# Performance work log

Hardware: AMD Instinct MI355X
Metric: run time of the kernel (lower is better)

Reference implementation:

```python
"""Hybrid diffusion / flow-matching backbone: DEPTH layers of a parallel-head-group trunk.

Each layer has two sub-layers, both with sandwich RMSNorm and adaLN modulation:
  1. token mixing: ONE combined input projection whose columns are split into
     (a) a grouped-query attention head group (per-head RMS-normalised q/k, 2-D axial
         rotary over the latent grid, bidirectional, swept in 128-query blocks) and
     (b) an FNet Fourier head group (real part of the 2-D DFT over (positions,
         group channels) per channel group, then a per-group linear map);
     each group output is RMS-normalised, the groups are concatenated, and ONE
     output projection maps back to D_MODEL.
  2. channel mixing: gated MLP with a centred width-3 depthwise convolution over
     positions on the gate branch before GELU (ConvGLU / MixFFN style).
Context tokens form an un-noised prefix that runs through the SAME weights,
modulated by c_ctx instead of c; they read only context tokens, latent tokens
read all context tokens plus all latent tokens.

Inputs:  x (BATCH, SEQ, D_MODEL), c (BATCH, D_MODEL), ctx (BATCH, CTX_LEN, D_MODEL),
         c_ctx (D_MODEL,), plus per-layer stacked weights (leading axis DEPTH).
Output:  latent stream (BATCH, SEQ, D_MODEL).
"""
import jax, jax.numpy as jnp
from jax import lax

D_MODEL = 2048
BATCH = 8
SEQ = 2048
DEPTH = 2

GRID_W = 64
CTX_LEN = 256
MIX_WIDTH = D_MODEL
ATTN_WIDTH = MIX_WIDTH // 2
FOURIER_WIDTH = MIX_WIDTH - ATTN_WIDTH
HEAD_DIM = 128
N_Q_HEADS = ATTN_WIDTH // HEAD_DIM
N_KV_HEADS = max(1, N_Q_HEADS // 4)
Q_PER_KV = N_Q_HEADS // N_KV_HEADS
FOURIER_GROUP = 128
N_FOURIER_GROUPS = FOURIER_WIDTH // FOURIER_GROUP
FFN_DIM = ((8 * D_MODEL // 3 + 255) // 256) * 256
ROPE_THETA = 10000.0
Q_BLOCK = 128
EPS = 1e-6
N_MOD = 6
Q_END = N_Q_HEADS * HEAD_DIM
K_END = Q_END + N_KV_HEADS * HEAD_DIM
V_END = K_END + N_KV_HEADS * HEAD_DIM
IN_WIDTH = V_END + FOURIER_WIDTH


def rms_norm(x, g):
    xf = x.astype(jnp.float32)
    y = xf * lax.rsqrt(jnp.mean(xf * xf, axis=-1, keepdims=True) + EPS)
    return (y * g.astype(jnp.float32)).astype(x.dtype)


def modulate(x, g_pre, shift, scale):
    return rms_norm(x, g_pre) * (1 + scale) + shift


def rope_tables(n):
    """2-D axial rotary angles: first 32 pairs encode row, last 32 pairs encode column."""
    rows = n // GRID_W
    row = jnp.repeat(jnp.arange(rows), GRID_W).astype(jnp.float32)
    col = jnp.tile(jnp.arange(GRID_W), rows).astype(jnp.float32)
    n_pairs_axis = HEAD_DIM // 4
    freqs = ROPE_THETA ** (-jnp.arange(n_pairs_axis, dtype=jnp.float32) / n_pairs_axis)
    ang = jnp.concatenate([row[:, None] * freqs, col[:, None] * freqs], axis=-1)
    return jnp.cos(ang), jnp.sin(ang)


def apply_rope(x, cos, sin):
    """x: (B, N, ..., HEAD_DIM); adjacent channel pairs are rotated."""
    n = x.shape[1]
    bshape = (1, n) + (1,) * (x.ndim - 3) + (HEAD_DIM // 2,)
    c, s = cos.reshape(bshape), sin.reshape(bshape)
    xf = x.astype(jnp.float32).reshape(x.shape[:-1] + (HEAD_DIM // 2, 2))
    e, o = xf[..., 0], xf[..., 1]
    out = jnp.stack([e * c - o * s, e * s + o * c], axis=-1)
    return out.reshape(x.shape).astype(x.dtype)


def attend(q, k, v):
    """q: (B, Tq, KVH, G, hd); k, v: (B, Tk, KVH, hd) -> (B, Tq, KVH, G, hd)."""
    s = jnp.einsum('bqkgd,bskd->bkgqs', q, k).astype(jnp.float32) * (HEAD_DIM ** -0.5)
    p = jax.nn.softmax(s, axis=-1).astype(v.dtype)
    return jnp.einsum('bkgqs,bskd->bqkgd', p, v)


def latent_attention(q, k_lat, v_lat, k_ctx, v_ctx):
    """Latent queries attend in one softmax to all latent keys plus all context keys."""
    b, n = q.shape[:2]
    k_all = jnp.concatenate([k_lat, k_ctx], axis=1)
    v_all = jnp.concatenate([v_lat, v_ctx], axis=1)
    nb = n // Q_BLOCK
    qb = jnp.moveaxis(q.reshape((b, nb, Q_BLOCK) + q.shape[2:]), 1, 0)
    out = lax.map(lambda blk: attend(blk, k_all, v_all), qb)
    return jnp.moveaxis(out, 0, 1).reshape(b, n, ATTN_WIDTH)


def split_proj(p):
    b, t = p.shape[:2]
    q = p[..., :Q_END].reshape(b, t, N_KV_HEADS, Q_PER_KV, HEAD_DIM)
    k = p[..., Q_END:K_END].reshape(b, t, N_KV_HEADS, HEAD_DIM)
    v = p[..., K_END:V_END].reshape(b, t, N_KV_HEADS, HEAD_DIM)
    f = p[..., V_END:]
    return q, k, v, f


def fourier_mix(u, w_four):
    """u: (B, T, FOURIER_WIDTH). Real part of the 2-D DFT over (positions, group channels)."""
    b, t = u.shape[:2]
    g = u.reshape(b, t, N_FOURIER_GROUPS, FOURIER_GROUP).astype(jnp.float32)
    f = jnp.fft.fft2(g, axes=(1, 3), norm='ortho').real.astype(u.dtype)
    return jnp.einsum('btgc,gcd->btgd', f, w_four).reshape(b, t, FOURIER_WIDTH)


def merge_groups(attn_out, four_out, g_attn, g_four, w_out):
    y = jnp.concatenate([rms_norm(attn_out, g_attn), rms_norm(four_out, g_four)], axis=-1)
    return y @ w_out


def dwconv3(u, w, b):
    """Centred width-3 depthwise convolution over positions with zero padding."""
    up = jnp.pad(u, ((0, 0), (1, 1), (0, 0)))
    return up[:, :-2] * w[0] + up[:, 1:-1] * w[1] + up[:, 2:] * w[2] + b


def conv_glu(h, w_up, conv_w, conv_b, w_down):
    u = h @ w_up
    gate, val = u[..., :FFN_DIM], u[..., FFN_DIM:]
    return (jax.nn.gelu(dwconv3(gate, conv_w, conv_b)) * val) @ w_down


def setup_inputs(seed: int = 0) -> dict:
    key = jax.random.key(seed)
    ks = jax.random.split(key, 21)
    f32 = jnp.float32

    def nrm(k, shape, s):
        return s * jax.random.normal(k, shape, f32)

    def gain(k, shape):
        return 1.0 + 0.1 * jax.random.normal(k, shape, f32)

    return {
        "x": nrm(ks[0], (BATCH, SEQ, D_MODEL), 1.0),
        "c": nrm(ks[1], (BATCH, D_MODEL), 1.0),
        "ctx": nrm(ks[2], (BATCH, CTX_LEN, D_MODEL), 1.0),
        "c_ctx": nrm(ks[3], (D_MODEL,), 1.0),
        "w_mod": nrm(ks[4], (DEPTH, D_MODEL, N_MOD * D_MODEL), 0.5 * D_MODEL ** -0.5),
        "b_mod": nrm(ks[5], (DEPTH, N_MOD * D_MODEL), 0.02),
        "g_pre_mix": gain(ks[6], (DEPTH, D_MODEL)),
        "g_post_mix": gain(ks[7], (DEPTH, D_MODEL)),
        "g_pre_ffn": gain(ks[8], (DEPTH, D_MODEL)),
        "g_post_ffn": gain(ks[9], (DEPTH, D_MODEL)),
        "w_in": nrm(ks[10], (DEPTH, D_MODEL, IN_WIDTH), D_MODEL ** -0.5),
        "q_norm": gain(ks[11], (DEPTH, HEAD_DIM)),
        "k_norm": gain(ks[12], (DEPTH, HEAD_DIM)),
        "w_four": nrm(ks[13], (DEPTH, N_FOURIER_GROUPS, FOURIER_GROUP, FOURIER_GROUP), FOURIER_GROUP ** -0.5),
        "g_attn_out": gain(ks[14], (DEPTH, ATTN_WIDTH)),
        "g_four_out": gain(ks[15], (DEPTH, FOURIER_WIDTH)),
        "w_out": nrm(ks[16], (DEPTH, MIX_WIDTH, D_MODEL), MIX_WIDTH ** -0.5),
        "w_up": nrm(ks[17], (DEPTH, D_MODEL, 2 * FFN_DIM), D_MODEL ** -0.5),
        "conv_w": nrm(ks[18], (DEPTH, 3, FFN_DIM), 3 ** -0.5),
        "conv_b": nrm(ks[19], (DEPTH, FFN_DIM), 0.02),
        "w_down": nrm(ks[20], (DEPTH, FFN_DIM, D_MODEL), FFN_DIM ** -0.5),
    }


def reference(x, c, ctx, c_ctx, w_mod, b_mod, g_pre_mix, g_post_mix, g_pre_ffn, g_post_ffn,
              w_in, q_norm, k_norm, w_four, g_attn_out, g_four_out, w_out,
              w_up, conv_w, conv_b, w_down):
    b, n, d = x.shape
    ROWS = n // GRID_W
    cos, sin = rope_tables(ROWS * GRID_W)
    xc = ctx
    silu_c = jax.nn.silu(c)
    silu_cc = jax.nn.silu(c_ctx)

    for i in range(DEPTH):
        last = i == DEPTH - 1
        mod_l = (silu_c @ w_mod[i] + b_mod[i]).reshape(b, N_MOD, 1, d)
        mod_c = (silu_cc @ w_mod[i] + b_mod[i]).reshape(N_MOD, d)

        h_l = modulate(x, g_pre_mix[i], mod_l[:, 0], mod_l[:, 1])
        h_c = modulate(xc, g_pre_mix[i], mod_c[0], mod_c[1])

        q_l, k_l, v_l, f_l = split_proj(h_l @ w_in[i])
        q_l = apply_rope(rms_norm(q_l, q_norm[i]), cos, sin)
        k_l = apply_rope(rms_norm(k_l, k_norm[i]), cos, sin)

        if last:
            p_kv = h_c @ w_in[i][:, Q_END:V_END]
            k_c = rms_norm(p_kv[..., :K_END - Q_END].reshape(b, -1, N_KV_HEADS, HEAD_DIM), k_norm[i])
            v_c = p_kv[..., K_END - Q_END:].reshape(b, -1, N_KV_HEADS, HEAD_DIM)
        else:
            q_c, k_c, v_c, f_c = split_proj(h_c @ w_in[i])
            q_c = rms_norm(q_c, q_norm[i])
            k_c = rms_norm(k_c, k_norm[i])

        attn_l = latent_attention(q_l, k_l, v_l, k_c, v_c)
        four_l = fourier_mix(f_l, w_four[i])
        mix_l = merge_groups(attn_l, four_l, g_attn_out[i], g_four_out[i], w_out[i])
        x_new = x + mod_l[:, 2] * rms_norm(mix_l, g_post_mix[i])

        if not last:
            attn_c = attend(q_c, k_c, v_c).reshape(b, -1, ATTN_WIDTH)
            four_c = fourier_mix(f_c, w_four[i])
            mix_c = merge_groups(attn_c, four_c, g_attn_out[i], g_four_out[i], w_out[i])
            xc = xc + mod_c[2] * rms_norm(mix_c, g_post_mix[i])
        x = x_new

        h_l = modulate(x, g_pre_ffn[i], mod_l[:, 3], mod_l[:, 4])
        y_l = conv_glu(h_l, w_up[i], conv_w[i], conv_b[i], w_down[i])
        x = x + mod_l[:, 5] * rms_norm(y_l, g_post_ffn[i])
        if not last:
            h_c = modulate(xc, g_pre_ffn[i], mod_c[3], mod_c[4])
            y_c = conv_glu(h_c, w_up[i], conv_w[i], conv_b[i], w_down[i])
            xc = xc + mod_c[5] * rms_norm(y_c, g_post_ffn[i])

    return x
```

## Files before the change

kernel.hip:

```cpp
#include <hip/hip_runtime.h>
#include <hip/hip_bf16.h>
#include <hip/hip_cooperative_groups.h>
#include <cstdio>
#include <cstdint>
namespace cg = cooperative_groups;

constexpr int DM = 2048, NB = 8, SEQ = 2048, CTXL = 256, DEPTH = 2;
constexpr int ML = NB * SEQ, MC = NB * CTXL, MT = ML + MC;
constexpr int INW = 2560, QKVW = 1536, FFN = 5632, UPW = 2 * FFN, NMODC = 6 * DM;
constexpr int SKV = SEQ + CTXL;
constexpr float EPS = 1e-6f;
constexpr int NTHREADS = 512, NWAVES = 8;

#define LAS __attribute__((address_space(3)))
typedef unsigned short bf16_t;
typedef short bf16x8 __attribute__((ext_vector_type(8)));
typedef float f32x4 __attribute__((ext_vector_type(4)));
typedef float f32x2 __attribute__((ext_vector_type(2)));
typedef unsigned u32x4 __attribute__((ext_vector_type(4)));
typedef unsigned u32x2 __attribute__((ext_vector_type(2)));
using f32x16 = __attribute__((ext_vector_type(16))) float;
using s16x4 = __attribute__((ext_vector_type(4))) short;

constexpr size_t MiB = 1u << 20;
constexpr size_t WS_MOD = 1 * MiB;
constexpr size_t WS_MODP = 2 * MiB;
constexpr size_t WS_CWS = 16 * MiB;
constexpr size_t WS_D256 = 17 * MiB;
constexpr size_t WS_D2048 = 18 * MiB;
constexpr size_t WS_WIN = 34 * MiB;
constexpr size_t WS_WOUT = 54 * MiB;
constexpr size_t WS_WUP = 70 * MiB;
constexpr size_t WS_WDN = 158 * MiB;
constexpr size_t WS_XC = 202 * MiB;
constexpr size_t WS_H = 218 * MiB;
constexpr size_t WS_MIX = 290 * MiB;
constexpr size_t WS_R1 = 362 * MiB;
constexpr size_t WS_P = WS_R1;
constexpr size_t WS_QN = WS_R1 + 90 * MiB;
constexpr size_t WS_KALL = WS_R1 + 126 * MiB;
constexpr size_t WS_VALL = WS_R1 + 135 * MiB;
constexpr size_t WS_YTL = WS_R1 + 144 * MiB;
constexpr size_t WS_YTC = WS_R1 + 208 * MiB;
constexpr size_t WS_ATTO = WS_R1 + 216 * MiB;
constexpr size_t WS_FOURO = WS_R1 + 252 * MiB;
constexpr size_t WS_ZP = WS_R1 + 200 * MiB;
constexpr size_t WS_GV = WS_R1 + 207 * MiB;
constexpr size_t WS_VV = WS_R1 + 214 * MiB;
constexpr size_t WS_NYQ = 1 * MiB + 960 * 1024;
constexpr size_t WS_YPART = WS_R1 + 288 * MiB;
constexpr size_t WS_XS = WS_R1 + 320 * MiB;
constexpr size_t WS_END = WS_R1 + 396 * MiB;
constexpr int CWL_OFF = 131072 + 1024;
constexpr int QKP_OFF = CWL_OFF + 4096;
constexpr int LDS_BYTES = 131072 + 1024 + 4096 + 8192;

struct Params { const float* in[21]; float* out; unsigned char* ws; };
typedef const __attribute__((address_space(4))) Params* KP;

__device__ __forceinline__ unsigned cvt_pk_bf16(float lo, float hi) { unsigned r; asm volatile("v_cvt_pk_bf16_f32 %0, %1, %2" : "=v"(r) : "v"(lo), "v"(hi)); return r; }
__device__ __forceinline__ float bf_lo(unsigned w) { return __uint_as_float(w << 16); }
__device__ __forceinline__ float bf_hi(unsigned w) { return __uint_as_float(w & 0xffff0000u); }
__device__ __forceinline__ float wave_sum(float v) {
#pragma unroll
    for (int o = 1; o < 64; o <<= 1) v += __shfl_xor(v, o);
    return v;
}
__device__ __forceinline__ float gelu_tanh(float z) {
    const float t = z * (0.044715f * z * z + 1.f);
    const float e = __builtin_amdgcn_exp2f(t * (-2.f * 0.7978845608028654f * 1.4426950408889634f));
    return z * __builtin_amdgcn_rcpf(1.f + e);
}

namespace pg8 {
constexpr int BM = 256, BK = 64, HALF = 128, HTB = HALF * BK * 2, STAGE_BYTES = 8 * HTB, NXCD = 8, WGM = 8;
__device__ __forceinline__ int lds_byte(int r, int c) { const int st = (r >> 4) * 2 + (c >> 5), rr = r & 15, cc = c & 31, ob = rr * 64 + cc * 2; return st * 1024 + (ob ^ (((ob >> 9) & 1) << 5)); }
__device__ __forceinline__ void stage_rc(int b, int& R, int& C) { const int st = b / 1024, sb = b % 1024, swz = sb ^ (((sb >> 9) & 1) << 5); R = (st >> 1) * 16 + swz / 64; C = (st & 1) * 32 + (swz % 64) / 2; }
__device__ __forceinline__ int perm32(int rho) { const int n = rho >> 4, i = rho & 15; return 8 * (i >> 2) + 4 * n + (i & 3); }

struct Unit { int pm, pn, ks; };
struct Job {
    const bf16_t* A; const bf16_t* B; bf16_t* O;
    int lda, ldb, ldc, K, nM, nN;
    int ksplit; long ostride_ks;
    int amod, bdiv; long astride, bstride_m, bstride_n;
    int mode; float scale; bf16_t* O2;
    const float* cw; const float* cb; float* zp; float* gv; float* vv;
    const bf16_t* xs; float* outf; const float* gate; const float* gpost; float* xbuf; unsigned* pcnt;
    bf16_t* qn; bf16_t* kall; bf16_t* vall;
    __device__ __forceinline__ const char* aptr(const Unit& u) const { return (const char*)(A + (size_t)(u.pm % amod) * astride + (size_t)u.ks * K); }
    __device__ __forceinline__ const char* bptr(const Unit& u) const { return (const char*)(B + (size_t)(u.pm / bdiv) * bstride_m + (size_t)u.pn * bstride_n + (size_t)u.ks * K); }
};
struct StaticOrder {
    int nM, nN, nwg, G, c, panel;
    __device__ void init(int nM_, int nN_, int G_, int c_) { nM = nM_; nN = nN_; nwg = nM * nN; G = G_; c = c_; panel = 0; }
    __device__ bool next(int i, Unit& u) const {
        if (panel) { const int cp = (G % 8 == 0) ? (c % 8) * (G / 8) + c / 8 : c; const long Lp = (long)i * G + cp; if (Lp >= nwg) return false; u.pm = (int)(Lp / nN); u.pn = (int)(Lp % nN); u.ks = 0; return true; }
        const long L = (long)i * G + c; if (L >= nwg) return false;
        int wgid = (int)L; { const int q = nwg / NXCD, r = nwg % NXCD, xcd = wgid % NXCD, off = wgid / NXCD; wgid = (xcd < r ? xcd * (q + 1) : r * (q + 1) + (xcd - r) * q) + off; }
        const int nig = WGM * nN, gid = wgid / nig, fm = gid * WGM, gsz = (nM - fm) < WGM ? (nM - fm) : WGM;
        u.pm = fm + ((wgid % nig) % gsz); u.pn = (wgid % nig) / gsz; u.ks = 0; return true;
    }
};

__device__ __forceinline__ void epilogue(const Job& J, const f32x4 (&acc)[2][2][4][2], const Unit& u, int wr, int wc, int fr, int fq, LAS unsigned char* lds, int upar) {
    asm volatile("" : "+v"(fr), "+v"(fq));
    const float sc = J.scale;
    if (J.mode == 0 || (J.mode == 3 && u.pn >= 6)) {
        const int row0 = u.pm * BM + wr * 64 + fr, col0 = u.pn * BM + wc * 32 + 8 * fq;
#pragma unroll
        for (int ai = 0; ai < 2; ++ai)
#pragma unroll
            for (int m = 0; m < 4; ++m) { bf16_t* rowp = J.O + (size_t)u.ks * J.ostride_ks + (size_t)(row0 + ai * HALF + m * 16) * J.ldc + col0;
#pragma unroll
                for (int bj = 0; bj < 2; ++bj) { const f32x4 v0 = acc[ai][bj][m][0] * sc, v1 = acc[ai][bj][m][1] * sc;
                    u32x4 w; w.x = cvt_pk_bf16(v0[0], v0[1]); w.y = cvt_pk_bf16(v0[2], v0[3]); w.z = cvt_pk_bf16(v1[0], v1[1]); w.w = cvt_pk_bf16(v1[2], v1[3]);
                    *(u32x4*)(rowp + bj * HALF) = w; } }
    } else if (J.mode == 4) {
        const int lane = fq * 16 + fr, wid = wr * 4 + wc, rl0 = wr * 64 + fr;
        LAS float* part = (LAS float*)(lds + QKP_OFF);
        LAS float* Srs = part + 1024;
#pragma unroll
        for (int ai = 0; ai < 2; ++ai)
#pragma unroll
            for (int m = 0; m < 4; ++m) { float sq = 0.f;
#pragma unroll
                for (int bj = 0; bj < 2; ++bj)
#pragma unroll
                    for (int n = 0; n < 2; ++n) { const f32x4 a = acc[ai][bj][m][n]; sq += (a[0] * a[0] + a[1] * a[1]) + (a[2] * a[2] + a[3] * a[3]); }
                sq += __shfl_xor(sq, 16); sq += __shfl_xor(sq, 32);
                if (fq == 0) part[(rl0 + 128 * ai + 16 * m) * 4 + wc] = sq; }
        asm volatile("s_waitcnt lgkmcnt(0)" ::: "memory"); __builtin_amdgcn_s_barrier(); asm volatile("" ::: "memory");
        const int prow = wid * 32 + (lane & 31);
        if (lane < 32) { const f32x4 p4 = *(const LAS f32x4*)(part + prow * 4);
            __hip_atomic_store(J.xbuf + ((size_t)u.pm * BM + prow) * 8 + u.pn, (p4[0] + p4[1]) + (p4[2] + p4[3]), __ATOMIC_RELAXED, __HIP_MEMORY_SCOPE_AGENT); }
        asm volatile("s_waitcnt vmcnt(0)" ::: "memory");
        if (lane == 0) __hip_atomic_fetch_add(J.pcnt + 64 * u.pm, 1u, __ATOMIC_RELAXED, __HIP_MEMORY_SCOPE_AGENT);
        if (wid == 0) { unsigned sp = 0;
            while ((unsigned)__builtin_amdgcn_readfirstlane((int)__hip_atomic_load(J.pcnt + 64 * u.pm, __ATOMIC_RELAXED, __HIP_MEMORY_SCOPE_AGENT)) < 64u) { __builtin_amdgcn_s_sleep(2); if (++sp > (1u << 16)) break; }
            __builtin_amdgcn_fence(__ATOMIC_ACQUIRE, "agent"); }
        asm volatile("s_waitcnt vmcnt(0) lgkmcnt(0)" ::: "memory"); __builtin_amdgcn_s_barrier(); asm volatile("" ::: "memory");
        if (lane < 32) { const float* xb = J.xbuf + ((size_t)u.pm * BM + prow) * 8; float t = 0.f;
#pragma unroll
            for (int q = 0; q < 8; ++q) t += __hip_atomic_load(xb + q, __ATOMIC_RELAXED, __HIP_MEMORY_SCOPE_AGENT);
            Srs[prow] = __builtin_amdgcn_rsqf(t * (1.f / DM) + EPS); }
        asm volatile("s_waitcnt lgkmcnt(0)" ::: "memory"); __builtin_amdgcn_s_barrier(); asm volatile("" ::: "memory");
        const int col0 = u.pn * BM + wc * 32 + 8 * fq;
        const float* gt = J.gate + (size_t)(u.pm >> 3) * NMODC + col0; const float* gp = J.gpost + col0;
        float gg[2][8];
#pragma unroll
        for (int bj = 0; bj < 2; ++bj)
#pragma unroll
            for (int h = 0; h < 2; ++h) { const f32x4 a = *(const f32x4*)(gt + bj * HALF + 4 * h), b = *(const f32x4*)(gp + bj * HALF + 4 * h);
#pragma unroll
                for (int i = 0; i < 4; ++i) gg[bj][4 * h + i] = a[i] * b[i]; }
#pragma unroll
        for (int ai = 0; ai < 2; ++ai)
#pragma unroll
            for (int m = 0; m < 4; ++m) { const int r = rl0 + 128 * ai + 16 * m; const float rs = Srs[r]; const size_t off = ((size_t)u.pm * BM + r) * DM + col0;
#pragma unroll
                for (int bj = 0; bj < 2; ++bj) { const u32x4 xw = *(const u32x4*)(J.xs + off + bj * HALF);
                    const f32x4 a0 = acc[ai][bj][m][0], a1 = acc[ai][bj][m][1];
                    f32x4 o0, o1;
                    o0[0] = bf_lo(xw.x) + gg[bj][0] * rs * a0[0]; o0[1] = bf_hi(xw.x) + gg[bj][1] * rs * a0[1]; o0[2] = bf_lo(xw.y) + gg[bj][2] * rs * a0[2]; o0[3] = bf_hi(xw.y) + gg[bj][3] * rs * a0[3];
                    o1[0] = bf_lo(xw.z) + gg[bj][4] * rs * a1[0]; o1[1] = bf_hi(xw.z) + gg[bj][5] * rs * a1[1]; o1[2] = bf_lo(xw.w) + gg[bj][6] * rs * a1[2]; o1[3] = bf_hi(xw.w) + gg[bj][7] * rs * a1[3];
                    *(f32x4*)(J.outf + off + bj * HALF) = o0; *(f32x4*)(J.outf + off + bj * HALF + 4) = o1; }
                __builtin_amdgcn_sched_barrier(0); }
    } else if (J.mode == 3) {
        const bool lat = u.pm < 64, nrm = u.pn < 5;
        const int rl0 = wr * 64 + fr, cl = wc * 32 + 8 * fq;
        if (nrm) {
            LAS float* part = (LAS float*)(lds + QKP_OFF);
#pragma unroll
            for (int ai = 0; ai < 2; ++ai)
#pragma unroll
                for (int m = 0; m < 4; ++m)
#pragma unroll
                    for (int bj = 0; bj < 2; ++bj) { const f32x4 a = acc[ai][bj][m][0], b = acc[ai][bj][m][1];
                        float sq = (a[0] * a[0] + a[1] * a[1]) + (a[2] * a[2] + a[3] * a[3]) + (b[0] * b[0] + b[1] * b[1]) + (b[2] * b[2] + b[3] * b[3]);
                        sq += __shfl_xor(sq, 16); sq += __shfl_xor(sq, 32);
                        if (fq == 0) part[(rl0 + 128 * ai + 16 * m) * 8 + bj * 4 + wc] = sq; }
            asm volatile("s_waitcnt lgkmcnt(0)" ::: "memory"); __builtin_amdgcn_s_barrier(); asm volatile("" ::: "memory");
        }
        const LAS float* nw = (const LAS float*)(lds + CWL_OFF) + (u.pn == 4 ? 128 : 0) + cl;
        float gw[8];
        { const f32x4 a = *(const LAS f32x4*)nw, b = *(const LAS f32x4*)(nw + 4); gw[0] = a[0]; gw[1] = a[1]; gw[2] = a[2]; gw[3] = a[3]; gw[4] = b[0]; gw[5] = b[1]; gw[6] = b[2]; gw[7] = b[3]; }
        float frq[4];
#pragma unroll
        for (int i = 0; i < 4; ++i) frq[i] = __builtin_amdgcn_exp2f(-(float)((16 * wc + 4 * fq + i) & 31) * (13.287712379549449f / 32.f));
#pragma unroll
        for (int ai = 0; ai < 2; ++ai)
#pragma unroll
            for (int m = 0; m < 4; ++m) {
                const int rl = rl0 + 128 * ai + 16 * m, t = ((u.pm & 7) << 8) + rl;
                float cs[4], sn[4];
#pragma unroll
                for (int i = 0; i < 4; ++i) { cs[i] = 1.f; sn[i] = 0.f; }
                if (lat && nrm) { const float pos = (float)(wc < 2 ? (t >> 6) : (t & 63));
#pragma unroll
                    for (int i = 0; i < 4; ++i) { float rev = pos * frq[i] * 0.15915494309189535f; rev -= floorf(rev); cs[i] = __builtin_amdgcn_cosf(rev); sn[i] = __builtin_amdgcn_sinf(rev); } }
                const size_t row = (size_t)u.pm * BM + rl;
                const size_t kvrow = lat ? (size_t)(u.pm >> 3) * SKV + t : (size_t)(u.pm - 64) * SKV + SEQ + rl;
#pragma unroll
                for (int bj = 0; bj < 2; ++bj) {
                    float v[8];
#pragma unroll
                    for (int e = 0; e < 8; ++e) v[e] = acc[ai][bj][m][e >> 2][e & 3];
                    if (nrm) { const f32x4 p4 = *(const LAS f32x4*)((const LAS float*)(lds + QKP_OFF) + rl * 8 + bj * 4);
                        const float rs = __builtin_amdgcn_rsqf(((p4[0] + p4[1]) + (p4[2] + p4[3])) * (1.f / 128.f) + EPS);
#pragma unroll
                        for (int i = 0; i < 4; ++i) { const float e0 = v[2 * i] * rs * gw[2 * i], o0 = v[2 * i + 1] * rs * gw[2 * i + 1];
                            v[2 * i] = e0 * cs[i] - o0 * sn[i]; v[2 * i + 1] = e0 * sn[i] + o0 * cs[i]; } }
                    u32x4 w; w.x = cvt_pk_bf16(v[0], v[1]); w.y = cvt_pk_bf16(v[2], v[3]); w.z = cvt_pk_bf16(v[4], v[5]); w.w = cvt_pk_bf16(v[6], v[7]);
                    bf16_t* dst = u.pn < 4 ? J.qn + row * 1024 + (2 * u.pn + bj) * 128 + cl : (u.pn == 4 ? J.kall : J.vall) + kvrow * 256 + bj * 128 + cl;
                    *(u32x4*)dst = w;
                }
                __builtin_amdgcn_sched_barrier(0);
            }
    } else if (J.mode == 2) {
        const int colg = u.pn * 128 + wc * 32 + 8 * fq, rowb = u.pm * BM + wr * 128 + fr * 8;
        const LAS float* cwl = (const LAS float*)(lds + CWL_OFF + upar * 2048) + wc * 32 + 8 * fq;
        f32x2 w0[4], w1[4], w2[4], bb[4];
#pragma unroll
        for (int h = 0; h < 2; ++h) { const f32x4 a = *(const LAS f32x4*)(cwl + 4 * h), b = *(const LAS f32x4*)(cwl + 128 + 4 * h), c = *(const LAS f32x4*)(cwl + 256 + 4 * h), d = *(const LAS f32x4*)(cwl + 384 + 4 * h);
            w0[2 * h] = (f32x2){a[0], a[1]}; w0[2 * h + 1] = (f32x2){a[2], a[3]}; w1[2 * h] = (f32x2){b[0], b[1]}; w1[2 * h + 1] = (f32x2){b[2], b[3]};
            w2[2 * h] = (f32x2){c[0], c[1]}; w2[2 * h + 1] = (f32x2){c[2], c[3]}; bb[2 * h] = (f32x2){d[0], d[1]}; bb[2 * h + 1] = (f32x2){d[2], d[3]}; }
#define GP2(j, q) ((f32x2){acc[(j) >> 2][0][(j) & 3][(q) >> 1][((q) & 1) * 2], acc[(j) >> 2][0][(j) & 3][(q) >> 1][((q) & 1) * 2 + 1]})
#define VP2(j, q) ((f32x2){acc[(j) >> 2][1][(j) & 3][(q) >> 1][((q) & 1) * 2], acc[(j) >> 2][1][(j) & 3][(q) >> 1][((q) & 1) * 2 + 1]})
        f32x2 gprev[4], gnext[4];
#pragma unroll
        for (int q = 0; q < 4; ++q) {
            const f32x2 last = GP2(7, q), first = GP2(0, q);
            gprev[q].x = __uint_as_float((unsigned)__builtin_amdgcn_update_dpp(0, (int)__float_as_uint(last.x), 0x111, 0xf, 0xf, false));
            gprev[q].y = __uint_as_float((unsigned)__builtin_amdgcn_update_dpp(0, (int)__float_as_uint(last.y), 0x111, 0xf, 0xf, false));
            gnext[q].x = __uint_as_float((unsigned)__builtin_amdgcn_update_dpp(0, (int)__float_as_uint(first.x), 0x101, 0xf, 0xf, false));
            gnext[q].y = __uint_as_float((unsigned)__builtin_amdgcn_update_dpp(0, (int)__float_as_uint(first.y), 0x101, 0xf, 0xf, false));
        }
        bf16_t* orow = J.O + (size_t)rowb * FFN + colg;
#pragma unroll
        for (int j = 0; j < 8; ++j) {
            f32x2 z[4]; unsigned ow[4];
#pragma unroll
            for (int q = 0; q < 4; ++q) {
                const f32x2 gp = j == 0 ? gprev[q] : GP2(j == 0 ? 0 : j - 1, q);
                const f32x2 gn = j == 7 ? gnext[q] : GP2(j == 7 ? 7 : j + 1, q);
                z[q] = gp * w0[q] + (GP2(j, q) * w1[q] + (gn * w2[q] + bb[q]));
                const f32x2 zz = z[q], t = zz * (zz * zz * 0.044715f + 1.0f), ex = t * (-2.302208198f);
                f32x2 d; d.x = __builtin_amdgcn_exp2f(ex.x); d.y = __builtin_amdgcn_exp2f(ex.y); d = d + 1.0f;
                f32x2 r; r.x = __builtin_amdgcn_rcpf(d.x); r.y = __builtin_amdgcn_rcpf(d.y);
                const f32x2 a = zz * r * VP2(j, q);
                ow[q] = cvt_pk_bf16(a.x, a.y);
            }
            u32x4 w; w.x = ow[0]; w.y = ow[1]; w.z = ow[2]; w.w = ow[3];
            *(u32x4*)(orow + (size_t)j * FFN) = w;
            if ((j == 0 && fr == 0) || (j == 7 && fr == 15)) {
                const size_t sb = (size_t)(u.pm * 4 + wr * 2 + (j == 7 ? 1 : 0)) * FFN + colg;
                *(f32x4*)(J.zp + sb) = (f32x4){z[0].x, z[0].y, z[1].x, z[1].y}; *(f32x4*)(J.zp + sb + 4) = (f32x4){z[2].x, z[2].y, z[3].x, z[3].y};
                *(f32x4*)(J.gv + sb) = acc[j >> 2][0][j & 3][0]; *(f32x4*)(J.gv + sb + 4) = acc[j >> 2][0][j & 3][1];
                *(f32x4*)(J.vv + sb) = acc[j >> 2][1][j & 3][0]; *(f32x4*)(J.vv + sb + 4) = acc[j >> 2][1][j & 3][1];
            }
        }
#undef GP2
#undef VP2
    } else {
        const bool lat = u.pn < 64;
        const int b = lat ? (u.pn >> 3) : (u.pn - 64), tbase = lat ? (u.pn & 7) * 256 : 0;
        const int ldy = lat ? SEQ : 2 * CTXL; const size_t halfoff = lat ? (size_t)1024 * SEQ : (size_t)CTXL;
        bf16_t* base = (lat ? J.O + (size_t)(b * 2048 + u.pm * 128) * ldy : J.O2 + (size_t)(b * 1024 + u.pm * 128) * ldy) + tbase + wc * 32 + 8 * fq;
#pragma unroll
        for (int ai = 0; ai < 2; ++ai)
#pragma unroll
            for (int m = 0; m < 4; ++m) { bf16_t* rowp = base + (size_t)(wr * 64 + m * 16 + fr) * ldy + ai * halfoff;
#pragma unroll
                for (int bj = 0; bj < 2; ++bj) { const f32x4 v0 = acc[ai][bj][m][0] * sc, v1 = acc[ai][bj][m][1] * sc;
                    u32x4 w; w.x = cvt_pk_bf16(v0[0], v0[1]); w.y = cvt_pk_bf16(v0[2], v0[3]); w.z = cvt_pk_bf16(v1[0], v1[1]); w.w = cvt_pk_bf16(v1[2], v1[3]);
                    *(u32x4*)(rowp + bj * HALF) = w; } }
    }
}

__device__ __forceinline__ void gemm_phase(LAS unsigned char* lds, const Job& g, const StaticOrder& S, const int tid) {
    const int wid = __builtin_amdgcn_readfirstlane(tid >> 6), lane = tid & 63, wr = wid >> 2, wc = wid & 3, fr = lane & 15, fq = lane >> 4;
    const int K = g.K, nt = K / BK;
    unsigned voffA[2], voffB[2];
#pragma unroll
    for (int i = 0; i < 2; ++i) { int R, C; stage_rc(tid * 16 + i * 8192, R, C); const int Rb = (R & ~31) + perm32(R & 31);
        const int Ra = g.mode == 2 ? ((R >> 6) * 128 + (R & 15) * 8 + ((R >> 4) & 3)) : R;
        voffA[i] = (unsigned)(Ra * g.lda + C) * 2u; voffB[i] = (unsigned)(Rb * g.ldb + C) * 2u; }
    const size_t kstep = (size_t)(BK * 2);
    const size_t hstepA = (size_t)(g.mode == 2 ? 4 : HALF) * g.lda * 2, hstepB = (size_t)HALF * g.ldb * 2;
    const unsigned ldsw = (unsigned)wid * 1024u;
    const int aoff = lds_byte(wr * 64 + fr, fq * 8), boff = lds_byte(wc * 32 + fr, fq * 8);
#define PG8_SA(b, h) (((b) * 2 + (h)) * HTB)
#define PG8_SB(b, h) ((4 + (b) * 2 + (h)) * HTB)
#define PG8_STAGE(bufoff, gbase, voff) do { _Pragma("unroll") for (int _i = 0; _i < 2; ++_i) \
        __builtin_amdgcn_global_load_lds((const unsigned*)((const char*)(gbase) + (voff)[_i]), (LAS unsigned*)(lds + (bufoff) + ldsw + _i * 8192), 16, 0, 0); } while (0)
#define PG8_LDA(dst, b, h) do { _Pragma("unroll") for (int m = 0; m < 4; ++m) _Pragma("unroll") for (int k = 0; k < 2; ++k) dst[m][k] = *(const LAS bf16x8*)(lds + PG8_SA(b, h) + aoff + m * 2048 + k * 1024); } while (0)
#define PG8_LDB(dst, b, h) do { _Pragma("unroll") for (int n = 0; n < 2; ++n) _Pragma("unroll") for (int k = 0; k < 2; ++k) dst[n][k] = *(const LAS bf16x8*)(lds + PG8_SB(b, h) + boff + n * 2048 + k * 1024); } while (0)
#define PG8_MMA(ai, bj, At, Bt) do { __builtin_amdgcn_s_setprio(1); _Pragma("unroll") for (int m = 0; m < 4; ++m) _Pragma("unroll") for (int n = 0; n < 2; ++n) _Pragma("unroll") for (int k = 0; k < 2; ++k) \
        acc[ai][bj][m][n] = __builtin_amdgcn_mfma_f32_16x16x32_bf16(Bt[n][k], At[m][k], acc[ai][bj][m][n], 0, 0, 0); __builtin_amdgcn_s_setprio(0); } while (0)
#define PG8_WAIT_V(n) asm volatile("s_waitcnt vmcnt(" #n ")" ::: "memory")
#define PG8_WAIT_L(n) asm volatile("s_waitcnt lgkmcnt(" #n ")" ::: "memory")
#define PG8_BAR __builtin_amdgcn_s_barrier()
#define PG8_SCHED __builtin_amdgcn_sched_barrier(0)
    Unit cur, nxt; int ui = 0;
#define PG8_FIXKS(u) do { if (g.ksplit > 1) { (u).ks = (u).pn / g.nN; (u).pn -= (u).ks * g.nN; } } while (0)
    if (!S.next(0, cur)) return;
    PG8_FIXKS(cur);
    f32x4 acc[2][2][4][2];
#pragma unroll
    for (int a = 0; a < 2; ++a)
#pragma unroll
        for (int b = 0; b < 2; ++b)
#pragma unroll
            for (int m = 0; m < 4; ++m)
#pragma unroll
                for (int n = 0; n < 2; ++n) acc[a][b][m][n] = (f32x4){0.f, 0.f, 0.f, 0.f};
    bf16x8 At[4][2], B0[2][2], B1[2][2];
    const char* cA = g.aptr(cur); const char* cB = g.bptr(cur);
    PG8_STAGE(PG8_SB(0, 0), cB, voffB); PG8_STAGE(PG8_SB(0, 1), cB + hstepB, voffB); PG8_STAGE(PG8_SA(0, 0), cA, voffA); PG8_STAGE(PG8_SA(0, 1), cA + hstepA, voffA);
    if (wr == 1) PG8_BAR;
    PG8_WAIT_V(2); PG8_BAR;
    PG8_STAGE(PG8_SB(1, 0), cB + kstep, voffB); PG8_STAGE(PG8_SA(1, 0), cA + kstep, voffA); PG8_STAGE(PG8_SB(1, 1), cB + hstepB + kstep, voffB);
    PG8_WAIT_V(6); PG8_BAR;
    for (;;) {
        const bool has_next = S.next(ui + 1, nxt);
        if (has_next) PG8_FIXKS(nxt);
        if (g.mode == 2) {
            const int arr = wid >> 1;
            const float* src = (arr < 3 ? g.cw + arr * FFN : g.cb) + cur.pn * 128 + (wid & 1) * 64 + lane;
            __builtin_amdgcn_global_load_lds((const unsigned*)src, (LAS unsigned*)(lds + CWL_OFF + (ui & 1) * 2048 + wid * 256), 4, 0, 0);
        }
        const char* nA = has_next ? g.aptr(nxt) : cA; const char* nB = has_next ? g.bptr(nxt) : cB;
        for (int t = 0; t < nt; t += 2) {
            const bool last = (t == nt - 2);
            const char* a1 = cA + (size_t)(t + 1) * kstep;
            const char* a2 = last ? nA : cA + (size_t)(t + 2) * kstep; const char* b2 = last ? nB : cB + (size_t)(t + 2) * kstep;
            const char* a3 = a2 + kstep; const char* b3 = b2 + kstep;
            PG8_LDB(B0, 0, 0); PG8_LDB(B1, 0, 1); PG8_SCHED; PG8_LDA(At, 0, 0); PG8_STAGE(PG8_SA(1, 1), a1 + hstepA, voffA);
            PG8_WAIT_V(8); PG8_WAIT_L(0); PG8_BAR; PG8_MMA(0, 0, At, B0); PG8_MMA(0, 1, At, B1); PG8_BAR; PG8_SCHED;
            PG8_LDA(At, 0, 1); PG8_STAGE(PG8_SB(0, 0), b2, voffB); PG8_STAGE(PG8_SB(0, 1), b2 + hstepB, voffB); PG8_STAGE(PG8_SA(0, 0), a2, voffA);
            PG8_WAIT_V(8); PG8_WAIT_L(0); PG8_BAR; PG8_MMA(1, 0, At, B0); PG8_MMA(1, 1, At, B1); PG8_BAR; PG8_SCHED;
            PG8_LDB(B0, 1, 0); PG8_LDB(B1, 1, 1); PG8_SCHED; PG8_LDA(At, 1, 0); PG8_STAGE(PG8_SA(0, 1), a2 + hstepA, voffA);
            PG8_WAIT_V(8); PG8_WAIT_L(0); PG8_BAR; PG8_MMA(0, 0, At, B0); PG8_MMA(0, 1, At, B1); PG8_BAR; PG8_SCHED;
            PG8_LDA(At, 1, 1); PG8_STAGE(PG8_SB(1, 0), b3, voffB); PG8_STAGE(PG8_SB(1, 1), b3 + hstepB, voffB); PG8_STAGE(PG8_SA(1, 0), a3, voffA);
            PG8_WAIT_V(8); PG8_WAIT_L(0); PG8_BAR; PG8_MMA(1, 0, At, B0); PG8_MMA(1, 1, At, B1); PG8_BAR; PG8_SCHED;
        }
        if (wr == 0) PG8_BAR;
        epilogue(g, acc, cur, wr, wc, fr, fq, lds, ui & 1);
        if (!has_next) break;
#pragma unroll
        for (int a = 0; a < 2; ++a)
#pragma unroll
            for (int b = 0; b < 2; ++b)
#pragma unroll
                for (int m = 0; m < 4; ++m)
#pragma unroll
                    for (int n = 0; n < 2; ++n) acc[a][b][m][n] = (f32x4){0.f, 0.f, 0.f, 0.f};
        cur = nxt; cA = nA; cB = nB; ++ui;
        if (wr == 1) PG8_BAR;
    }
    PG8_WAIT_V(0);
    PG8_BAR;
#undef PG8_FIXKS
#undef PG8_SA
#undef PG8_SB
#undef PG8_STAGE
#undef PG8_LDA
#undef PG8_LDB
#undef PG8_MMA
#undef PG8_WAIT_V
#undef PG8_WAIT_L
#undef PG8_BAR
#undef PG8_SCHED
}
}

namespace att {
using bf16 = __hip_bfloat16;
constexpr int D = 128, NW = 8, QBLK = 32, KVBLK = 64;
constexpr float SCALE = 0.088388347648318440f;
constexpr float THR = 8.f;
#ifndef ATT_SDEPTH
#define ATT_SDEPTH 2
#endif
constexpr int LDQ = 1024, LDK = 256, LDO = 1024;
constexpr size_t SHM_V = KVBLK * D * 2, SHM_K = KVBLK * D * 2, SHM_ATTN = 2 * SHM_V + 2 * SHM_K + NW * 64 * 4;
#define KSWZ(row, colB) ((row) * 256 + ((colB) ^ (((row) & 7) << 4)))
#define SBAR() __builtin_amdgcn_sched_barrier(0)
__device__ __forceinline__ int crow(int r, int hi) { return (r & 3) + 8 * (r >> 2) + 4 * hi; }
__device__ __forceinline__ unsigned cvtpk(float lo, float hi) { unsigned r; asm volatile("v_cvt_pk_bf16_f32 %0, %1, %2" : "=v"(r) : "v"(lo), "v"(hi)); return r; }
__device__ __forceinline__ bf16x8 ld8(const bf16* p) { return *reinterpret_cast<const bf16x8*>(p); }
__device__ __forceinline__ void partialSM(f32x16& p0, f32x16& p1, float& m_reg, float& mn, float& alpha) {
  constexpr float C = SCALE * 1.4426950408889634f;
  float pmax = p0[0]; for (int r = 1; r < 16; ++r) pmax = fmaxf(pmax, p0[r]); for (int r = 0; r < 16; ++r) pmax = fmaxf(pmax, p1[r]);
  { auto rr = __builtin_amdgcn_permlane32_swap(__float_as_uint(pmax), __float_as_uint(pmax), false, false);
    pmax = fmaxf(__uint_as_float(rr[0]), __uint_as_float(rr[1])); }
  if (__builtin_expect(__all(pmax - m_reg <= THR / SCALE), 1)) { mn = m_reg; alpha = 1.f; }
  else { mn = fmaxf(m_reg, pmax); alpha = __builtin_amdgcn_exp2f((m_reg - mn) * C); m_reg = mn; }
  float mnC = -mn * C;
  for (int r = 0; r < 16; ++r) p0[r] = fmaf(p0[r], C, mnC); for (int r = 0; r < 16; ++r) p1[r] = fmaf(p1[r], C, mnC);
  for (int r = 0; r < 16; ++r) p0[r] = __builtin_amdgcn_exp2f(p0[r]);
}
__device__ __forceinline__ void finishSM(f32x16& p0, f32x16& p1, float alpha, float& l_reg, bf16x8& pa0, bf16x8& pa1, bf16x8& pa2, bf16x8& pa3) {
  for (int r = 0; r < 16; ++r) p1[r] = __builtin_amdgcn_exp2f(p1[r]);
  float ps = 0; for (int r = 0; r < 16; ++r) ps += p0[r]; for (int r = 0; r < 16; ++r) ps += p1[r];
  { auto rr = __builtin_amdgcn_permlane32_swap(__float_as_uint(ps), __float_as_uint(ps), false, false);
    ps = __uint_as_float(rr[0]) + __uint_as_float(rr[1]); }
  l_reg = l_reg * alpha + ps;
#define PK4(P, BASE, OUT) do { unsigned a0 = cvtpk(P[BASE + 0], P[BASE + 1]), a1 = cvtpk(P[BASE + 2], P[BASE + 3]);   \
    unsigned b0 = cvtpk(P[BASE + 4], P[BASE + 5]), b1 = cvtpk(P[BASE + 6], P[BASE + 7]);                              \
    auto r0 = __builtin_amdgcn_permlane32_swap(a0, b0, false, false); auto r1 = __builtin_amdgcn_permlane32_swap(a1, b1, false, false); \
    u32x4 w = {r0[0], r1[0], r0[1], r1[1]}; OUT = *reinterpret_cast<bf16x8*>(&w); } while (0)
  PK4(p0, 0, pa0); PK4(p0, 8, pa1); PK4(p1, 0, pa2); PK4(p1, 8, pa3);
#undef PK4
}
__device__ __forceinline__ void qkt(f32x16& p0, f32x16& p1, const bf16* Ks, const bf16x8* qr, int r32, int hi) {
  p0 = f32x16{}; p1 = f32x16{};
  for (int d0 = 0; d0 < 8; ++d0) { int cb = (d0 * 16 + hi * 8) * 2;
    bf16x8 b0 = *reinterpret_cast<const bf16x8*>((const char*)Ks + KSWZ(r32, cb));
    bf16x8 b1 = *reinterpret_cast<const bf16x8*>((const char*)Ks + KSWZ(32 + r32, cb));
    p0 = __builtin_amdgcn_mfma_f32_32x32x16_bf16(b0, qr[d0], p0, 0, 0, 0);
    p1 = __builtin_amdgcn_mfma_f32_32x32x16_bf16(b1, qr[d0], p1, 0, 0, 0); }
}
__device__ __forceinline__ int v_st(int k, int c) { const int kk = (k & ~0xC) | ((k & 4) << 1) | ((k & 8) >> 1); return ((kk >> 3) * 4 + (c >> 5)) * 512 + ((kk & 7) * 32 + (c & 31)) * 2; }
__device__ __forceinline__ int v_rd_base(int lane) { return ((lane & 3) << 3) | (((lane >> 2) & 3) << 6) | (((lane >> 4) & 1) << 5) | (((lane >> 5) & 1) << 8); }
constexpr int v_rd_off(int d0, int ks, int half) { return d0 * 512 + ks * 4096 + half * 2048; }
template <int OFF> __device__ __forceinline__ s16x4 tr_read(int vb) {
  s16x4 r; asm volatile("ds_read_b64_tr_b16 %0, %1 offset:%2" : "=&v"(r) : "v"(vb), "i"(OFF) : "memory"); return r;
}
template <int D0> __device__ __forceinline__ void pv_one(f32x16& od, int vb, bf16x8 pa0, bf16x8 pa1, bf16x8 pa2, bf16x8 pa3) {
  const s16x4 l0 = tr_read<v_rd_off(D0, 0, 0)>(vb), h0 = tr_read<v_rd_off(D0, 0, 1)>(vb), l1 = tr_read<v_rd_off(D0, 1, 0)>(vb), h1 = tr_read<v_rd_off(D0, 1, 1)>(vb);
  const s16x4 l2 = tr_read<v_rd_off(D0, 2, 0)>(vb), h2 = tr_read<v_rd_off(D0, 2, 1)>(vb), l3 = tr_read<v_rd_off(D0, 3, 0)>(vb), h3 = tr_read<v_rd_off(D0, 3, 1)>(vb);
  asm volatile("s_waitcnt lgkmcnt(0)" ::: "memory"); SBAR();
#define PK(L, H) (bf16x8){L[0], L[1], L[2], L[3], H[0], H[1], H[2], H[3]}
  od = __builtin_amdgcn_mfma_f32_32x32x16_bf16(pa0, PK(l0, h0), od, 0, 0, 0);
  od = __builtin_amdgcn_mfma_f32_32x32x16_bf16(pa1, PK(l1, h1), od, 0, 0, 0);
  od = __builtin_amdgcn_mfma_f32_32x32x16_bf16(pa2, PK(l2, h2), od, 0, 0, 0);
  od = __builtin_amdgcn_mfma_f32_32x32x16_bf16(pa3, PK(l3, h3), od, 0, 0, 0);
#undef PK
}
__device__ __forceinline__ void pv_d0(f32x16* o, int vb, bf16x8 pa0, bf16x8 pa1, bf16x8 pa2, bf16x8 pa3) {
  pv_one<0>(o[0], vb, pa0, pa1, pa2, pa3); pv_one<1>(o[1], vb, pa0, pa1, pa2, pa3); pv_one<2>(o[2], vb, pa0, pa1, pa2, pa3); pv_one<3>(o[3], vb, pa0, pa1, pa2, pa3);
}
__device__ __forceinline__ void attn_dense_body(const bf16* __restrict__ Qb, const bf16* __restrict__ Kh, const bf16* __restrict__ Vh,
                                                bf16_t* __restrict__ Ob, int seq, char* lds, const int tid) {
  constexpr int SDEPTH = ATT_SDEPTH;
  const int wid = tid >> 6, lane = tid & 63, r32 = lane & 31, hi = lane >> 5;
  bf16* V_lds = (bf16*)lds; bf16* K_lds = (bf16*)(lds + 2 * SHM_V);
  float* ws = (float*)(lds + 2 * SHM_V + 2 * SHM_K) + wid * 64; float* li_l = ws; float* al_l = ws + 32;
  float m_reg = -1e30f, l_reg = 0; f32x16 o[4] = {}; bf16x8 qr[8];
  const bf16* Qw = Qb + (long)(wid * QBLK + r32) * LDQ + hi * 8;
#pragma unroll
  for (int d0 = 0; d0 < 8; ++d0) qr[d0] = ld8(Qw + d0 * 16);
  const int sr = tid >> 4, sc = (tid & 15) * 8, vst0 = v_st(sr, sc), vst1 = v_st(32 + sr, sc);
  const int vb0 = (int)(uintptr_t)V_lds + v_rd_base(lane);
  struct { bf16x8 vs0, vs1, ks0, ks1; } sr_[SDEPTH];
  const unsigned loff = (unsigned)(sr * LDK + sc) * 2u;
#define SLOAD(i, k0) do { const char* vb_ = (const char*)(Vh + (long)(k0) * LDK); const char* kb_ = (const char*)(Kh + (long)(k0) * LDK); \
    sr_[i].vs0 = *(const bf16x8*)(vb_ + loff); sr_[i].vs1 = *(const bf16x8*)(vb_ + 32 * LDK * 2 + loff); \
    sr_[i].ks0 = *(const bf16x8*)(kb_ + loff); sr_[i].ks1 = *(const bf16x8*)(kb_ + 32 * LDK * 2 + loff); } while (0)
#define SWRITE(b, i) do { *(bf16x8*)((char*)V_lds + (b) * SHM_V + vst0) = sr_[i].vs0;          \
    *(bf16x8*)((char*)V_lds + (b) * SHM_V + vst1) = sr_[i].vs1; int kc = sc * 2;               \
    *(bf16x8*)((char*)K_lds + (b) * SHM_K + KSWZ(sr, kc)) = sr_[i].ks0;                       \
    *(bf16x8*)((char*)K_lds + (b) * SHM_K + KSWZ(32 + sr, kc)) = sr_[i].ks1; } while (0)
#define SWAIT() do { if constexpr (SDEPTH == 2) asm volatile("s_waitcnt vmcnt(4)" ::: "memory"); else asm volatile("s_waitcnt vmcnt(0)" ::: "memory"); } while (0)
#define RESC(a) do { if (__any((a) < 1.f)) { if (hi == 0) al_l[r32] = (a); asm volatile("s_waitcnt lgkmcnt(0)" ::: "memory"); \
    for (int d = 0; d < 4; ++d) for (int r = 0; r < 16; ++r) o[d][r] *= al_l[crow(r, hi)]; } } while (0)
  f32x16 pA0, pA1, pB0, pB1; float mnA, mnB, alA, alB; bf16x8 pa0, pa1, pa2, pa3; const int NT = seq / KVBLK;
  constexpr int SE = 0, SO = SDEPTH - 1;
  SLOAD(SE, 0); asm volatile("s_waitcnt vmcnt(0)" ::: "memory"); SWRITE(0, SE); __syncthreads();
  qkt(pA0, pA1, K_lds, qr, r32, hi); partialSM(pA0, pA1, m_reg, mnA, alA);
  SLOAD(SO, KVBLK); if constexpr (SDEPTH == 2) { if (2 < NT) SLOAD(SE, 2 * KVBLK); }
  SWAIT(); SWRITE(1, SO); __syncthreads();
  for (int j = 1; j + 1 < NT; j += 2) {
    SBAR(); qkt(pB0, pB1, (bf16*)((char*)K_lds + SHM_K), qr, r32, hi);
    finishSM(pA0, pA1, alA, l_reg, pa0, pa1, pa2, pa3); SBAR();
    SLOAD(SO, (j + SDEPTH) * KVBLK); SBAR();
    pv_d0(o, vb0, pa0, pa1, pa2, pa3); partialSM(pB0, pB1, m_reg, mnB, alB);
    __syncthreads(); SWAIT(); SWRITE(0, SE);
    RESC(alB); __syncthreads();
    SBAR(); qkt(pA0, pA1, K_lds, qr, r32, hi);
    finishSM(pB0, pB1, alB, l_reg, pa0, pa1, pa2, pa3); SBAR();
    if (SDEPTH == 1 || j + 3 < NT) SLOAD(SE, (j + 1 + SDEPTH) * KVBLK); SBAR();
    pv_d0(o, vb0 + (int)SHM_V, pa0, pa1, pa2, pa3); partialSM(pA0, pA1, m_reg, mnA, alA);
    __syncthreads(); SWAIT(); SWRITE(1, SO);
    RESC(alA); __syncthreads();
  }
  SBAR(); qkt(pB0, pB1, (bf16*)((char*)K_lds + SHM_K), qr, r32, hi);
  finishSM(pA0, pA1, alA, l_reg, pa0, pa1, pa2, pa3); SBAR();
  pv_d0(o, vb0, pa0, pa1, pa2, pa3); partialSM(pB0, pB1, m_reg, mnB, alB);
  __syncthreads(); RESC(alB);
  finishSM(pB0, pB1, alB, l_reg, pa0, pa1, pa2, pa3); SBAR();
  pv_d0(o, vb0 + (int)SHM_V, pa0, pa1, pa2, pa3);
  if (hi == 0) li_l[r32] = l_reg; asm volatile("s_waitcnt lgkmcnt(0)" ::: "memory");
  float rli[16];
#pragma unroll
  for (int r = 0; r < 16; ++r) rli[r] = __builtin_amdgcn_rcpf(li_l[crow(r, hi)]);
  bf16_t* Ow = Ob + (long)(wid * QBLK) * LDO;
#pragma unroll
  for (int r = 0; r < 16; ++r) { int orow = crow(r, hi);
    for (int d0 = 0; d0 < 4; ++d0) Ow[(long)orow * LDO + d0 * 32 + r32] = (bf16_t)(cvtpk(o[d0][r] * rli[r], 0.f) & 0xffffu); }
#undef SLOAD
#undef SWRITE
#undef SWAIT
#undef RESC
}
#undef KSWZ
#undef SBAR
}

template <bool GLU> __device__ __forceinline__ void p0_transpose_item(const float* W, int K, int N, bf16_t* WT, LAS float* scr, int item, int lane) {
    const int nblk = N / 32, kb = item / nblk, nb = item % nblk, k0 = 64 * kb, n0 = 32 * nb;
    const int n0d = !GLU ? n0 : (n0 < FFN ? (n0 >> 7) * 256 + (n0 & 127) : ((n0 - FFN) >> 7) * 256 + 128 + ((n0 - FFN) & 127));
    float v[32];
    const float* wp0 = W + (size_t)(k0 + (lane >> 5)) * N + n0 + (lane & 31);
#pragma unroll
    for (int i = 0; i < 32; ++i) v[i] = wp0[(size_t)(2 * i) * N];
#pragma unroll
    for (int i = 0; i < 32; ++i) scr[(2 * i + (lane >> 5)) * 33 + (lane & 31)] = v[i];
    asm volatile("s_waitcnt lgkmcnt(0)" ::: "memory");
    const int c = lane & 7;
#pragma unroll
    for (int j = 0; j < 4; ++j) { const int n = (lane >> 3) + 8 * j; const LAS float* s = scr + (8 * c) * 33 + n;
        u32x4 o; o.x = cvt_pk_bf16(s[0 * 33], s[1 * 33]); o.y = cvt_pk_bf16(s[2 * 33], s[3 * 33]); o.z = cvt_pk_bf16(s[4 * 33], s[5 * 33]); o.w = cvt_pk_bf16(s[6 * 33], s[7 * 33]);
        *(u32x4*)(WT + (size_t)(n0d + n) * K + k0 + 8 * c) = o; }
    asm volatile("s_waitcnt lgkmcnt(0)" ::: "memory");
}

__device__ __forceinline__ void phase0(KP pp, LAS unsigned char* lds, int G, const int tid, const int bid) {
    const int lane = tid & 63, wave = tid >> 6;
    unsigned char* ws = pp->ws;
    LAS float* sv = (LAS float*)lds;
    for (int i = tid; i < 9 * DM; i += NTHREADS) { const int r = i / DM, k = i % DM; const float v = r < 8 ? pp->in[1][r * DM + k] : pp->in[3][k];
        sv[i] = v / (1.f + __expf(-v)); }
    __syncthreads();
    {
        const float* wmod = pp->in[4]; float* part = (float*)(ws + WS_MODP);
        LAS float* red = (LAS float*)(lds + 9 * DM * 4);
        const int grp = tid >> 7, t7 = tid & 127;
        for (int it = bid; it < 768; it += G) {
            const int L = it / 384, rem = it % 384, cb = rem % 24, kc = rem / 24;
            const int col = cb * 512 + t7 * 4, kb = kc * 128 + grp * 32;
            f32x4 acc[9];
#pragma unroll
            for (int r = 0; r < 9; ++r) acc[r] = (f32x4){0.f, 0.f, 0.f, 0.f};
            const float* wp = wmod + ((size_t)L * DM + kb) * NMODC + col;
#pragma unroll 8
            for (int k = 0; k < 32; ++k) { const f32x4 w = *(const f32x4*)(wp + (size_t)k * NMODC);
#pragma unroll
                for (int r = 0; r < 9; ++r) acc[r] += w * sv[r * DM + kb + k]; }
            if (grp > 0) {
#pragma unroll
                for (int r = 0; r < 9; ++r) *(LAS f32x4*)(red + ((grp - 1) * 9 + r) * 512 + t7 * 4) = acc[r];
            }
            __syncthreads();
            if (grp == 0) {
#pragma unroll
                for (int r = 0; r < 9; ++r) { f32x4 a = acc[r];
#pragma unroll
                    for (int g2 = 0; g2 < 3; ++g2) a += *(const LAS f32x4*)(red + (g2 * 9 + r) * 512 + t7 * 4);
                    *(f32x4*)(part + ((size_t)(kc * 2 + L) * 9 + r) * NMODC + col) = a; }
            }
            __syncthreads();
        }
    }
    __syncthreads();
    {
        LAS float* scr = (LAS float*)(lds + wave * 16384);
        const int gw = bid * NWAVES + wave, NGW = G * NWAVES;
        constexpr int I_IN = (DM / 64) * (INW / 32), I_OUT = (DM / 64) * (DM / 32), I_UP = (DM / 64) * (UPW / 32), I_DN = (FFN / 64) * (DM / 32);
        constexpr int PER = I_IN + I_OUT + I_UP + I_DN;
        for (int it = gw; it < 2 * PER; it += NGW) {
            const int L = it / PER; int r = it % PER;
            if (r < I_IN) { p0_transpose_item<false>(pp->in[10] + (size_t)L * DM * INW, DM, INW, (bf16_t*)(ws + WS_WIN) + (size_t)L * INW * DM, scr, r, lane); continue; } r -= I_IN;
            if (r < I_OUT) { p0_transpose_item<false>(pp->in[16] + (size_t)L * DM * DM, DM, DM, (bf16_t*)(ws + WS_WOUT) + (size_t)L * DM * DM, scr, r, lane); continue; } r -= I_OUT;
            if (r < I_UP) { p0_transpose_item<true>(pp->in[17] + (size_t)L * DM * UPW, DM, UPW, (bf16_t*)(ws + WS_WUP) + (size_t)L * UPW * DM, scr, r, lane); continue; } r -= I_UP;
            p0_transpose_item<false>(pp->in[20] + (size_t)L * FFN * DM, FFN, DM, (bf16_t*)(ws + WS_WDN) + (size_t)L * DM * FFN, scr, r, lane);
        }
    }
    __syncthreads();
    {
        const int gt = bid * NTHREADS + tid, NGT = G * NTHREADS;
        bf16_t* d2048 = (bf16_t*)(ws + WS_D2048);
        for (int it = gt; it < 2048 * 2048 / 8; it += NGT) {
            const int r = it / 256, t0 = (it % 256) * 8, k = r & 1023; float v[8];
#pragma unroll
            for (int e = 0; e < 8; ++e) { const float rev = (float)((k * (t0 + e)) & 2047) * (1.f / 2048.f);
                v[e] = r < 1024 ? __builtin_amdgcn_cosf(rev) : __builtin_amdgcn_sinf(rev); }
            u32x4 o; o.x = cvt_pk_bf16(v[0], v[1]); o.y = cvt_pk_bf16(v[2], v[3]); o.z = cvt_pk_bf16(v[4], v[5]); o.w = cvt_pk_bf16(v[6], v[7]);
            *(u32x4*)(d2048 + (size_t)r * 2048 + t0) = o;
        }
        bf16_t* d256 = (bf16_t*)(ws + WS_D256);
        for (int it = gt; it < 256 * 512 / 8; it += NGT) {
            const int k = it / 64, tt0 = (it % 64) * 8; float v[8];
#pragma unroll
            for (int e = 0; e < 8; ++e) { const int tt = tt0 + e, t = tt & 255; const float rev = (float)((k * t) & 255) * (1.f / 256.f);
                v[e] = tt < 256 ? __builtin_amdgcn_cosf(rev) : -__builtin_amdgcn_sinf(rev); }
            u32x4 o; o.x = cvt_pk_bf16(v[0], v[1]); o.y = cvt_pk_bf16(v[2], v[3]); o.z = cvt_pk_bf16(v[4], v[5]); o.w = cvt_pk_bf16(v[6], v[7]);
            *(u32x4*)(d256 + (size_t)k * 512 + tt0) = o;
        }
        LAS float* tab = (LAS float*)lds;
        LAS float* wl = (LAS float*)lds + 256;
        const float* wf = pp->in[13]; bf16_t* cws = (bf16_t*)(ws + WS_CWS);
        for (int it = bid; it < 256; it += G) {
            const int lg = it >> 4, half = (it >> 3) & 1, cblk = it & 7;
            __syncthreads();
            if (tid < 128) { const float rev = (float)tid * (1.f / 128.f); tab[tid] = __builtin_amdgcn_cosf(rev); tab[128 + tid] = __builtin_amdgcn_sinf(rev); }
#pragma unroll
            for (int i = 0; i < 8; ++i) *(LAS f32x4*)(wl + (i * 512 + tid) * 4) = *(const f32x4*)(wf + (size_t)lg * 16384 + (i * 512 + tid) * 4);
            __syncthreads();
            const int d = tid & 127, c0 = cblk * 16 + (tid >> 7) * 4;
            const LAS float* tb = tab + half * 128;
            float s0 = 0.f, s1 = 0.f, s2 = 0.f, s3 = 0.f;
#pragma unroll 8
            for (int l = 0; l < 128; ++l) { const float w = wl[l * 128 + d];
                s0 += tb[(l * c0) & 127] * w; s1 += tb[(l * (c0 + 1)) & 127] * w; s2 += tb[(l * (c0 + 2)) & 127] * w; s3 += tb[(l * (c0 + 3)) & 127] * w; }
            u32x2 o; o.x = cvt_pk_bf16(s0, s1); o.y = cvt_pk_bf16(s2, s3);
            *(u32x2*)(cws + ((size_t)lg * 256 + half * 128 + d) * 128 + c0) = o;
        }
    }
}

__device__ __forceinline__ void phase0b(KP pp, int G, const int tid, const int bid) {
    const int gt = bid * NTHREADS + tid, NGT = G * NTHREADS;
    const float* part = (const float*)(pp->ws + WS_MODP); float* mod = (float*)(pp->ws + WS_MOD); const float* bmod = pp->in[5];
    for (int i = gt; i < 2 * 9 * NMODC; i += NGT) {
        const int col = i % NMODC, L = i / (9 * NMODC);
        float s = bmod[L * NMODC + col];
#pragma unroll
        for (int kc = 0; kc < 16; ++kc) s += part[(size_t)kc * 2 * 9 * NMODC + i];
        mod[i] = s;
    }
}

struct RM {
    int nrows;
    const float* srcL; const float* srcC; const bf16_t* srcB; float* dstF; bf16_t* dstB;
    const bf16_t* y; const bf16_t* ysplit; const float* gate; const float* gpost;
    bf16_t* H; const float* gpre; const float* shift; const float* scale;
};
__device__ __forceinline__ void resid_mod(const RM& a, int G, const int tid, const int bid) {
    const int lane = tid & 63, gw = bid * NWAVES + (tid >> 6), NGW = G * NWAVES;
    for (int row = gw; row < a.nrows; row += NGW) {
        const bool lat = row < ML; const int mr = lat ? row / SEQ : 8;
        f32x4 x[8];
        if (a.srcB) {
            u32x2 w[8];
#pragma unroll
            for (int j = 0; j < 8; ++j) w[j] = *(const u32x2*)(a.srcB + (size_t)row * DM + j * 256 + lane * 4);
#pragma unroll
            for (int j = 0; j < 8; ++j) x[j] = (f32x4){bf_lo(w[j].x), bf_hi(w[j].x), bf_lo(w[j].y), bf_hi(w[j].y)};
        } else {
            const float* src = lat ? a.srcL + (size_t)row * DM : a.srcC + (size_t)(row - ML) * DM;
#pragma unroll
            for (int j = 0; j < 8; ++j) x[j] = *(const f32x4*)(src + j * 256 + lane * 4);
        }
        if (a.y) {
            const bf16_t* yr = a.y + (size_t)row * DM; f32x4 yv[8]; float ss = 0.f;
            if (lat || !a.ysplit) {
                u32x2 w[8];
#pragma unroll
                for (int j = 0; j < 8; ++j) w[j] = *(const u32x2*)(yr + j * 256 + lane * 4);
#pragma unroll
                for (int j = 0; j < 8; ++j) yv[j] = (f32x4){bf_lo(w[j].x), bf_hi(w[j].x), bf_lo(w[j].y), bf_hi(w[j].y)};
            } else {
#pragma unroll
                for (int j = 0; j < 8; ++j) yv[j] = (f32x4){0.f, 0.f, 0.f, 0.f};
#pragma unroll
                for (int ks = 0; ks < 4; ++ks) {
                    u32x2 w[8];
#pragma unroll
                    for (int j = 0; j < 8; ++j) w[j] = *(const u32x2*)(a.ysplit + ((size_t)ks * MC + (row - ML)) * DM + j * 256 + lane * 4);
#pragma unroll
                    for (int j = 0; j < 8; ++j) yv[j] += (f32x4){bf_lo(w[j].x), bf_hi(w[j].x), bf_lo(w[j].y), bf_hi(w[j].y)};
                }
            }
#pragma unroll
            for (int j = 0; j < 8; ++j) ss += (yv[j].x * yv[j].x + yv[j].y * yv[j].y) + (yv[j].z * yv[j].z + yv[j].w * yv[j].w);
            const float rstd = __builtin_amdgcn_rsqf(wave_sum(ss) * (1.f / DM) + EPS);
            const float* gt = a.gate + (size_t)mr * NMODC;
#pragma unroll
            for (int j = 0; j < 8; ++j) { const int e = j * 256 + lane * 4; const f32x4 g = *(const f32x4*)(gt + e), gp = *(const f32x4*)(a.gpost + e);
                x[j] = x[j] + g * (yv[j] * rstd * gp);
                if (a.dstB) { u32x2 w; w.x = cvt_pk_bf16(x[j].x, x[j].y); w.y = cvt_pk_bf16(x[j].z, x[j].w); *(u32x2*)(a.dstB + (size_t)row * DM + e) = w;
                    x[j] = (f32x4){bf_lo(w.x), bf_hi(w.x), bf_lo(w.y), bf_hi(w.y)}; }
                else *(f32x4*)(a.dstF + (size_t)row * DM + e) = x[j]; }
        }
        if (a.H) {
            float ss = 0.f;
#pragma unroll
            for (int j = 0; j < 8; ++j) ss += (x[j].x * x[j].x + x[j].y * x[j].y) + (x[j].z * x[j].z + x[j].w * x[j].w);
            const float rstd = __builtin_amdgcn_rsqf(wave_sum(ss) * (1.f / DM) + EPS);
            const float* sh = a.shift + (size_t)mr * NMODC; const float* scl = a.scale + (size_t)mr * NMODC; bf16_t* hr = a.H + (size_t)row * DM;
#pragma unroll
            for (int j = 0; j < 8; ++j) { const int e = j * 256 + lane * 4; const f32x4 g = *(const f32x4*)(a.gpre + e), s1 = *(const f32x4*)(scl + e), s0 = *(const f32x4*)(sh + e);
                const f32x4 h = (x[j] * rstd * g) * (s1 + 1.f) + s0; u32x2 w; w.x = cvt_pk_bf16(h.x, h.y); w.y = cvt_pk_bf16(h.z, h.w);
                *(u32x2*)(hr + e) = w; }
        }
    }
}

__device__ __forceinline__ void merge_phase(const bf16_t* attO, const bf16_t* fourO, const float* nyq, const float* gattn, const float* gfour, bf16_t* Y, int nrows, int G, const int tid, const int bid) {
    const int lane = tid & 63, gw = bid * NWAVES + (tid >> 6), NGW = G * NWAVES;
    for (int row = gw; row < nrows; row += NGW) {
        f32x4 a[4], f[4]; float sa = 0.f, sf = 0.f;
#pragma unroll
        for (int j = 0; j < 4; ++j) { const u32x2 w = *(const u32x2*)(attO + (size_t)row * 1024 + j * 256 + lane * 4); a[j] = (f32x4){bf_lo(w.x), bf_hi(w.x), bf_lo(w.y), bf_hi(w.y)}; }
        if (row < ML) {
            const int b = row >> 11, k = row & 2047, kk = k <= 1024 ? k : 2048 - k; const float sg = k <= 1024 ? -1.f : 1.f;
            const bool hasS = (kk != 0 && kk != 1024);
            const bf16_t* crow = fourO + ((size_t)b * 2048 + (kk < 1024 ? kk : 0)) * 1024; const bf16_t* srow = fourO + ((size_t)b * 2048 + 1024 + (hasS ? kk : 0)) * 1024;
            u32x2 wc[4], wsn[4];
#pragma unroll
            for (int j = 0; j < 4; ++j) { wc[j] = *(const u32x2*)(crow + j * 256 + lane * 4); wsn[j] = *(const u32x2*)(srow + j * 256 + lane * 4); }
#pragma unroll
            for (int j = 0; j < 4; ++j) { f32x4 c = (f32x4){bf_lo(wc[j].x), bf_hi(wc[j].x), bf_lo(wc[j].y), bf_hi(wc[j].y)};
                if (kk == 1024) c = *(const f32x4*)(nyq + b * 1024 + j * 256 + lane * 4);
                const f32x4 sv = (f32x4){bf_lo(wsn[j].x), bf_hi(wsn[j].x), bf_lo(wsn[j].y), bf_hi(wsn[j].y)};
                f[j] = hasS ? c + sv * sg : c; }
        } else {
#pragma unroll
            for (int j = 0; j < 4; ++j) { const u32x2 w = *(const u32x2*)(fourO + (size_t)row * 1024 + j * 256 + lane * 4); f[j] = (f32x4){bf_lo(w.x), bf_hi(w.x), bf_lo(w.y), bf_hi(w.y)}; }
        }
#pragma unroll
        for (int j = 0; j < 4; ++j) {
            sa += (a[j].x * a[j].x + a[j].y * a[j].y) + (a[j].z * a[j].z + a[j].w * a[j].w);
            sf += (f[j].x * f[j].x + f[j].y * f[j].y) + (f[j].z * f[j].z + f[j].w * f[j].w); }
        const float ra = __builtin_amdgcn_rsqf(wave_sum(sa) * (1.f / 1024.f) + EPS), rf = __builtin_amdgcn_rsqf(wave_sum(sf) * (1.f / 1024.f) + EPS);
        bf16_t* yr = Y + (size_t)row * DM;
#pragma unroll
        for (int j = 0; j < 4; ++j) { const int e = j * 256 + lane * 4; const f32x4 ga = *(const f32x4*)(gattn + e), gf = *(const f32x4*)(gfour + e);
            const f32x4 va = a[j] * ra * ga, vf = f[j] * rf * gf; u32x2 w; w.x = cvt_pk_bf16(va.x, va.y); w.y = cvt_pk_bf16(va.z, va.w); *(u32x2*)(yr + e) = w;
            w.x = cvt_pk_bf16(vf.x, vf.y); w.y = cvt_pk_bf16(vf.z, vf.w); *(u32x2*)(yr + 1024 + e) = w; }
    }
}

__device__ __forceinline__ void nyq_phase(const bf16_t* YTL, float* nyq, int G, const int tid, const int bid) {
    const int lane = tid & 63, gw = bid * NWAVES + (tid >> 6), NGW = G * NWAVES;
    for (int idx = gw; idx < NB * 1024; idx += NGW) {
        const int b = idx >> 10, ch = idx & 1023;
        const bf16_t* r = YTL + ((size_t)(b * 2) * 1024 + ch) * SEQ + lane * 8;
        float s = 0.f;
#pragma unroll
        for (int i = 0; i < 4; ++i) { const u32x4 w = *(const u32x4*)(r + i * 512);
            s += (bf_lo(w.x) - bf_hi(w.x)) + (bf_lo(w.y) - bf_hi(w.y)) + (bf_lo(w.z) - bf_hi(w.z)) + (bf_lo(w.w) - bf_hi(w.w)); }
        s = wave_sum(s);
        if (lane == 0) nyq[idx] = s * (1.f / 512.f);
    }
}

__device__ __forceinline__ void glufix_phase(bf16_t* Aact, const float* zp, const float* gv, const float* vv, const float* cw, int nrows, int G, const int tid, const int bid) {
    const int gt = bid * NTHREADS + tid, NGT = G * NTHREADS;
    constexpr int NC4 = FFN / 4;
    const int nitems = (nrows / 256) * 4 * NC4;
    for (int it = gt; it < nitems; it += NGT) {
        const int brow = it / NC4, col = (it % NC4) * 4, k = brow & 3, pm = brow >> 2;
        const int r = pm * 256 + (k == 0 ? 0 : k == 1 ? 127 : k == 2 ? 128 : 255);
        const int slen = r < ML ? SEQ : CTXL;
        f32x4 miss = (f32x4){0.f, 0.f, 0.f, 0.f}; const float* wsel = cw + ((k & 1) ? 2 * FFN : 0) + col;
        if (k == 0) { if ((r % slen) != 0) miss = *(const f32x4*)(gv + (size_t)(brow - 1) * FFN + col); }
        else if (k == 3) { if (((r + 1) % slen) != 0) miss = *(const f32x4*)(gv + (size_t)(brow + 1) * FFN + col); }
        else miss = *(const f32x4*)(gv + (size_t)(k == 1 ? brow + 1 : brow - 1) * FFN + col);
        const f32x4 z = *(const f32x4*)(zp + (size_t)brow * FFN + col) + miss * *(const f32x4*)wsel, v = *(const f32x4*)(vv + (size_t)brow * FFN + col);
        u32x2 w; w.x = cvt_pk_bf16(gelu_tanh(z.x) * v.x, gelu_tanh(z.y) * v.y); w.y = cvt_pk_bf16(gelu_tanh(z.z) * v.z, gelu_tanh(z.w) * v.w);
        *(u32x2*)(Aact + (size_t)r * FFN + col) = w;
    }
}

#define XB_TMO      128
#define XB_XCNT(j)  (256  + 64 * (j))
#define XB_XSUB(j)  (1280 + 64 * (j))
#define XB_XGEN(j)  (2304 + 64 * (j))
#define XB_TOP      3328
#define XB_TOPGEN   3392
#define XCD_BAR_WORDS 3456
#define XB_SPIN_CAP (1u << 18)
__device__ __forceinline__ unsigned xb_ld(unsigned* p)              { return __hip_atomic_load(p, __ATOMIC_RELAXED, __HIP_MEMORY_SCOPE_AGENT); }
__device__ __forceinline__ unsigned xb_add(unsigned* p, unsigned v) { return __hip_atomic_fetch_add(p, v, __ATOMIC_RELAXED, __HIP_MEMORY_SCOPE_AGENT); }
__device__ __forceinline__ unsigned xb_xcc_id() { return (unsigned)__builtin_amdgcn_s_getreg((3 << 11) | 20) & 0xFu; }
#define XB_SPIN(cond, bar) do { unsigned _sp = 0; while (cond) { __builtin_amdgcn_s_sleep(1); \
    if ((++_sp & 255u) == 0u) { if (xb_ld(&(bar)[XB_TMO])) break; if (_sp > XB_SPIN_CAP) { atomicAdd(&(bar)[XB_TMO], 1u); break; } } } } while (0)
struct XcdBarrier { unsigned* bar; unsigned x; volatile LAS unsigned* st; };
__device__ __forceinline__ void xcd_barrier_complete(unsigned* bar, unsigned x, unsigned& nloc, unsigned& nx) {
    const unsigned G = gridDim.x * gridDim.y * gridDim.z;
    unsigned sum, cnt, mine, sp = 0u;
    for (;;) {
        sum = 0u; cnt = 0u; mine = 0u;
#pragma unroll
        for (unsigned j = 0; j < 16; ++j) { const unsigned c = xb_ld(&bar[XB_XCNT(j)]); sum += c; cnt += (c > 0u) ? 1u : 0u; mine = (j == x) ? c : mine; }
        if (sum == G) break;
        __builtin_amdgcn_s_sleep(1);
        if ((++sp & 255u) == 0u) { if (xb_ld(&bar[XB_TMO])) break; if (sp > XB_SPIN_CAP) { atomicAdd(&bar[XB_TMO], 1u); break; } }
    }
    nloc = mine > 0u ? mine : 1u; nx = cnt > 0u ? cnt : 1u;
}
__device__ __forceinline__ void xcd_barrier(const XcdBarrier& b, const int tid) {
    asm volatile("s_waitcnt vmcnt(0)" ::: "memory");
    __syncthreads();
    if (tid == 0) {
        unsigned* bar = b.bar;
        __builtin_amdgcn_s_waitcnt(0);
        unsigned nloc = b.st[0], nx = b.st[1];
        if (nloc == 0u) { xcd_barrier_complete(bar, b.x, nloc, nx); b.st[0] = nloc; b.st[1] = nx; }
        const unsigned old = xb_add(&bar[XB_XSUB(b.x)], 1u);
        const unsigned gen = old / nloc;
        if (old + 1u == (gen + 1u) * nloc) {
            __builtin_amdgcn_fence(__ATOMIC_RELEASE, "agent");
            asm volatile("s_waitcnt vmcnt(0)" ::: "memory");
            const unsigned og = xb_add(&bar[XB_TOP], 1u);
            const unsigned tg = og / nx;
            if (og + 1u == (tg + 1u) * nx) xb_add(&bar[XB_TOPGEN], 1u);
            else XB_SPIN(xb_ld(&bar[XB_TOPGEN]) == tg, bar);
            __builtin_amdgcn_fence(__ATOMIC_ACQUIRE, "agent");
            xb_add(&bar[XB_XGEN(b.x)], 1u);
            asm volatile("s_waitcnt vmcnt(0)" ::: "memory");
        } else {
            XB_SPIN(xb_ld(&bar[XB_XGEN(b.x)]) == gen, bar);
            __builtin_amdgcn_fence(__ATOMIC_ACQUIRE, "agent");
            asm volatile("s_waitcnt vmcnt(0)" ::: "memory");
        }
    }
    __syncthreads();
}

enum { ST_P0 = 0, ST_P0B, ST_RM0, ST_G1, ST_QK, ST_ATT, ST_MRG, ST_G2, ST_RM1, ST_G3, ST_CGLU, ST_G4, ST_RM2 };

__global__ void __launch_bounds__(NTHREADS, 2) fwd_megakernel(Params p_arg) {
    (void)p_arg;
    extern __shared__ __attribute__((aligned(16))) unsigned char lds_raw[];
    cg::grid_group grid = cg::this_grid();
    const int G = gridDim.x;
    const int wv_u = __builtin_amdgcn_readfirstlane((int)(threadIdx.x >> 6));
    {
        volatile LAS unsigned* st0 = (volatile LAS unsigned*)((LAS unsigned char*)lds_raw + 131072);
        if (threadIdx.x < 2) st0[threadIdx.x] = 0u;
        __syncthreads();
        if (threadIdx.x == 0) { KP pp0 = (KP)__builtin_amdgcn_kernarg_segment_ptr(); (void)xb_add((unsigned*)pp0->ws + XB_XCNT(xb_xcc_id()), 1u); }
    }

    constexpr int NSTEPS = 3 + 10 * DEPTH;
#pragma unroll 1
    for (int step = 0; step < NSTEPS; ++step) {
        unsigned zv; asm volatile("v_mov_b32 %0, 0" : "=v"(zv));
        const int tid = wv_u * 64 + (int)__builtin_amdgcn_mbcnt_hi(~0u, __builtin_amdgcn_mbcnt_lo(~0u, zv));
        int bid = blockIdx.x; asm volatile("" : "+s"(bid));
        KP pp = (KP)__builtin_amdgcn_kernarg_segment_ptr(); asm volatile("" : "+s"(pp));
        unsigned char* ws = pp->ws;
        LAS unsigned char* lds = (LAS unsigned char*)lds_raw;
        float* mod = (float*)(ws + WS_MOD);
        bf16_t* Hb = (bf16_t*)(ws + WS_H); bf16_t* MIX = (bf16_t*)(ws + WS_MIX); bf16_t* U = (bf16_t*)(ws + WS_R1);
        bf16_t* Pb = (bf16_t*)(ws + WS_P); bf16_t* Qn = (bf16_t*)(ws + WS_QN); bf16_t* Kall = (bf16_t*)(ws + WS_KALL); bf16_t* Vall = (bf16_t*)(ws + WS_VALL);
        bf16_t* YTL = (bf16_t*)(ws + WS_YTL); bf16_t* YTC = (bf16_t*)(ws + WS_YTC); bf16_t* attO = (bf16_t*)(ws + WS_ATTO); bf16_t* fourO = (bf16_t*)(ws + WS_FOURO);
        bf16_t* XS = (bf16_t*)(ws + WS_XS); bf16_t* YPART = (bf16_t*)(ws + WS_YPART);
        const int kind = step < 3 ? step : 3 + (step - 3) % 10;
        const int L = step < 3 ? 0 : (step - 3) / 10;
        const bool lastL = (L == DEPTH - 1);
        const int mrows = lastL ? ML : MT;
        const float* modL = mod + (size_t)L * 9 * NMODC;
        if (kind == ST_RM2 && lastL) continue;
        int njobs = 0;
        if (kind == ST_P0) phase0(pp, lds, G, tid, bid);
        else if (kind == ST_P0B) phase0b(pp, G, tid, bid);
        else if (kind == ST_RM0 || kind == ST_RM1 || kind == ST_RM2) {
            RM a;
            a.srcL = pp->in[0]; a.srcC = pp->in[2]; a.srcB = nullptr; a.dstF = nullptr; a.dstB = nullptr; a.y = nullptr; a.ysplit = nullptr; a.gate = nullptr; a.gpost = nullptr;
            if (kind == ST_RM0) { a.nrows = MT; a.H = Hb; a.gpre = pp->in[6]; a.shift = mod; a.scale = mod + DM; }
            else if (kind == ST_RM1) { a.nrows = mrows; a.srcB = L == 0 ? nullptr : XS; a.dstB = XS; a.y = MIX; a.ysplit = lastL ? nullptr : YPART; a.gate = modL + 2 * DM; a.gpost = pp->in[7] + L * DM;
                a.H = Hb; a.gpre = pp->in[8] + L * DM; a.shift = modL + 3 * DM; a.scale = modL + 4 * DM; }
            else { a.nrows = mrows; a.srcB = XS; a.dstB = lastL ? nullptr : XS; a.dstF = pp->out; a.y = MIX; a.ysplit = lastL ? nullptr : YPART; a.gate = modL + 5 * DM; a.gpost = pp->in[9] + L * DM;
                a.H = lastL ? nullptr : Hb; a.gpre = pp->in[6] + (L + 1) * DM; a.shift = modL + 9 * NMODC; a.scale = modL + 9 * NMODC + DM; }
            resid_mod(a, G, tid, bid);
        }
        else if (kind == ST_QK) { njobs = 1; }
        else if (kind == ST_MRG) merge_phase(attO, fourO, (const float*)(ws + WS_NYQ), pp->in[14] + L * 1024, pp->in[15] + L * 1024, Hb, mrows, G, tid, bid);
        else if (kind == ST_CGLU) glufix_phase(U, (const float*)(ws + WS_ZP), (const float*)(ws + WS_GV), (const float*)(ws + WS_VV), pp->in[18] + (size_t)L * 3 * FFN, mrows, G, tid, bid);
        else if (kind == ST_ATT) {
            const int nunits = lastL ? 512 : 576;
            for (int u = bid; u < nunits; u += G) {
                const att::bf16 *Qb, *Kh, *Vh; bf16_t* Ob; int seq;
                if (u < 512) {
                    int pair, j;
                    if (G == 256) { const int i = u >> 8, cc = u & 255; pair = i * 8 + (cc & 7); j = cc >> 3; } else { pair = u >> 5; j = u & 31; }
                    const int b = pair >> 1, kvh = pair & 1, gq = j >> 3, qb = j & 7, h = kvh * 4 + gq;
                    const size_t qrow = (size_t)b * SEQ + qb * 256;
                    Qb = (const att::bf16*)(Qn + qrow * 1024 + h * 128); Ob = attO + qrow * 1024 + h * 128;
                    Kh = (const att::bf16*)(Kall + (size_t)b * SKV * 256 + kvh * 128); Vh = (const att::bf16*)(Vall + (size_t)b * SKV * 256 + kvh * 128); seq = SKV;
                } else {
                    const int v = u - 512, b = v >> 3, h = v & 7;
                    const size_t qrow = (size_t)ML + b * CTXL;
                    Qb = (const att::bf16*)(Qn + qrow * 1024 + h * 128); Ob = attO + qrow * 1024 + h * 128;
                    Kh = (const att::bf16*)(Kall + ((size_t)b * SKV + SEQ) * 256 + (h >> 2) * 128); Vh = (const att::bf16*)(Vall + ((size_t)b * SKV + SEQ) * 256 + (h >> 2) * 128); seq = CTXL;
                }
                att::attn_dense_body(Qb, Kh, Vh, Ob, seq, (char*)lds_raw, tid);
                __syncthreads();
            }
            nyq_phase(YTL, (float*)(ws + WS_NYQ), G, tid, bid);
            njobs = lastL ? 1 : 2;
        }
        else njobs = ((kind == ST_G2 || kind == ST_G4) && !lastL) ? 2 : 1;

        for (int j = 0; j < njobs; ++j) {
            pg8::Job J; J.ksplit = 1; J.ostride_ks = 0; J.amod = 1 << 30; J.bdiv = 1 << 30; J.bstride_m = 0; J.mode = 0; J.scale = 1.f; J.O2 = nullptr; J.cw = nullptr; J.cb = nullptr; J.zp = nullptr; J.gv = nullptr; J.vv = nullptr; J.qn = nullptr; J.kall = nullptr; J.vall = nullptr; J.xs = nullptr; J.outf = nullptr; J.gate = nullptr; J.gpost = nullptr; J.xbuf = nullptr; J.pcnt = nullptr;
            if (kind == ST_G1) { J.A = Hb; J.lda = DM; J.B = (const bf16_t*)(ws + WS_WIN) + (size_t)L * INW * DM; J.ldb = DM; J.K = DM; J.nM = MT / 256; J.nN = INW / 256; J.O = Pb; J.ldc = INW; J.mode = 3; J.qn = Qn; J.kall = Kall; J.vall = Vall; }
            else if (kind == ST_QK) { J.A = (const bf16_t*)(ws + WS_CWS) + (size_t)L * 8 * 256 * 128; J.lda = 128; J.B = Pb + QKVW; J.ldb = INW; J.K = 128; J.nM = 8; J.nN = mrows / 256;
                J.bdiv = 1; J.bstride_m = 128; J.O = YTL; J.O2 = YTC; J.ldc = 0; J.mode = 1; }
            else if (kind == ST_ATT) {
                if (j == 0) { J.A = (const bf16_t*)(ws + WS_D2048); J.lda = 2048; J.amod = 8; J.B = YTL; J.ldb = 2048; J.bdiv = 4; J.bstride_m = (long)1024 * 2048; J.K = 2048; J.nM = 64; J.nN = 4;
                    J.O = fourO; J.ldc = 1024; J.scale = 1.f / 512.f; }
                else { J.A = (const bf16_t*)(ws + WS_D256); J.lda = 512; J.amod = 1; J.B = YTC; J.ldb = 512; J.bdiv = 1; J.bstride_m = (long)1024 * 512; J.K = 512; J.nM = 8; J.nN = 4;
                    J.O = fourO + (size_t)ML * 1024; J.ldc = 1024; J.scale = 0.005524271728019903f; }
            }
            else if (kind == ST_G2) { J.A = Hb; J.lda = DM; J.B = (const bf16_t*)(ws + WS_WOUT) + (size_t)L * DM * DM; J.ldb = DM; J.K = DM; J.nM = ML / 256; J.nN = DM / 256; J.O = MIX; J.ldc = DM;
                if (j == 1) { J.A = Hb + (size_t)ML * DM; J.nM = MC / 256; J.ksplit = 4; J.K = DM / 4; J.O = YPART; J.ostride_ks = (long)MC * DM; } }
            else if (kind == ST_G3) { J.A = Hb; J.lda = DM; J.B = (const bf16_t*)(ws + WS_WUP) + (size_t)L * UPW * DM; J.ldb = DM; J.K = DM; J.nM = mrows / 256; J.nN = UPW / 256; J.O = U; J.ldc = FFN; J.mode = 2;
                J.cw = pp->in[18] + (size_t)L * 3 * FFN; J.cb = pp->in[19] + (size_t)L * FFN; J.zp = (float*)(ws + WS_ZP); J.gv = (float*)(ws + WS_GV); J.vv = (float*)(ws + WS_VV); }
            else { J.A = U; J.lda = FFN; J.B = (const bf16_t*)(ws + WS_WDN) + (size_t)L * DM * FFN; J.ldb = FFN; J.K = FFN; J.nM = ML / 256; J.nN = DM / 256; J.O = MIX; J.ldc = DM;
                if (j == 1) { J.A = U + (size_t)ML * FFN; J.nM = MC / 256; J.ksplit = 4; J.K = FFN / 4; J.O = YPART; J.ostride_ks = (long)MC * DM; }
                if (lastL) { J.mode = 4; J.xs = XS; J.outf = pp->out; J.gate = modL + 5 * DM; J.gpost = pp->in[9] + L * DM; J.xbuf = (float*)(ws + WS_MODP); J.pcnt = (unsigned*)ws + 4096; } }
            J.astride = (long)256 * J.lda; J.bstride_n = (long)256 * J.ldb;
            pg8::StaticOrder S; S.init(J.nM, J.nN * J.ksplit, G, bid); S.panel = (J.mode == 4);
            if (kind == ST_G1 && tid < 256) ((LAS float*)(lds + CWL_OFF))[tid] = tid < 128 ? pp->in[11][L * 128 + tid] : pp->in[12][L * 128 + tid - 128];
            __syncthreads();
            pg8::gemm_phase(lds, J, S, tid);
        }
        if (gridDim.y == 0x7fff) grid.sync();
        { XcdBarrier xb; xb.bar = (unsigned*)ws; xb.x = xb_xcc_id(); xb.st = (volatile LAS unsigned*)(lds + 131072); xcd_barrier(xb, tid); }
    }
}

extern "C" void kernel_launch(void* const* d_in, const int* in_sizes, int n_in, void* d_out, int out_size, void* d_ws, size_t ws_size, hipStream_t stream) {
    static int grid = 0;
    if (grid == 0) {
        if (n_in != 21 || out_size != ML * DM || ws_size < WS_END) { fprintf(stderr, "kernel_launch: unexpected shapes: n_in %d out %d ws %zu (need %zu)\n", n_in, out_size, ws_size, (size_t)WS_END); grid = -1; return; }
        int dev = 0, cus = 0, per_cu = 0;
        (void)hipGetDevice(&dev); (void)hipDeviceGetAttribute(&cus, hipDeviceAttributeMultiprocessorCount, dev);
        if (hipFuncSetAttribute((const void*)fwd_megakernel, hipFuncAttributeMaxDynamicSharedMemorySize, LDS_BYTES) != hipSuccess) { fprintf(stderr, "kernel_launch: hipFuncSetAttribute failed\n"); grid = -1; return; }
        if (hipOccupancyMaxActiveBlocksPerMultiprocessor(&per_cu, (const void*)fwd_megakernel, NTHREADS, LDS_BYTES) != hipSuccess || per_cu < 1) { fprintf(stderr, "kernel_launch: occupancy query gave %d\n", per_cu); (void)hipGetLastError(); per_cu = 1; }
        grid = cus;
        if (grid > cus * per_cu) grid = cus * per_cu;
    }
    if (grid < 0) return;
    if (hipMemsetAsync(d_ws, 0, 65536, stream) != hipSuccess) { fprintf(stderr, "kernel_launch: hipMemsetAsync failed\n"); return; }
    Params p{};
    for (int i = 0; i < 21; ++i) p.in[i] = (const float*)d_in[i];
    p.out = (float*)d_out; p.ws = (unsigned char*)d_ws;
    void* args[] = {&p};
    hipError_t e = hipLaunchCooperativeKernel((const void*)fwd_megakernel, dim3(grid), dim3(NTHREADS), args, LDS_BYTES, stream);
    if (e != hipSuccess) fprintf(stderr, "cooperative launch failed: %s (grid %d)\n", hipGetErrorString(e), grid);
}
```

Measured before the change: 3.841 ms.

## Fuse latent residual/RMS-modulate passes into G2/G4 GEMM epilogues via panel row-norm sync

Adds a mode-5 GEMM epilogue for the latent rows of the output-projection and down-projection GEMMs. It computes row RMS across column tiles through atomic partial sums and a per-panel counter wait, applies the gated residual update, writes the bf16 residual, then does a second panel reduction to produce the next sub-layer's modulated input. The standalone resid_mod passes now run only on the context rows, and the latent passes are skipped, removing full-tensor reread and rewrite traffic. Wave reductions switch to ds_swizzle and permlane32_swap, and the Job struct is slimmed to cut register pressure. The cost is panel-ordered scheduling with spin waits inside the GEMMs, which can stall workgroups and reduce overlap.

```diff
diff --git a/kernel.hip b/kernel.hip
--- a/kernel.hip
+++ b/kernel.hip
@@ -61,10 +61,11 @@
 __device__ __forceinline__ unsigned cvt_pk_bf16(float lo, float hi) { unsigned r; asm volatile("v_cvt_pk_bf16_f32 %0, %1, %2" : "=v"(r) : "v"(lo), "v"(hi)); return r; }
 __device__ __forceinline__ float bf_lo(unsigned w) { return __uint_as_float(w << 16); }
 __device__ __forceinline__ float bf_hi(unsigned w) { return __uint_as_float(w & 0xffff0000u); }
+template <int K> __device__ __forceinline__ float xor_get(float v) { return __uint_as_float((unsigned)__builtin_amdgcn_ds_swizzle((int)__float_as_uint(v), (K << 10) | 0x1f)); }
+__device__ __forceinline__ float half_sum(float v) { auto rr = __builtin_amdgcn_permlane32_swap(__float_as_uint(v), __float_as_uint(v), false, false); return __uint_as_float(rr[0]) + __uint_as_float(rr[1]); }
 __device__ __forceinline__ float wave_sum(float v) {
-#pragma unroll
-    for (int o = 1; o < 64; o <<= 1) v += __shfl_xor(v, o);
-    return v;
+    v += xor_get<1>(v); v += xor_get<2>(v); v += xor_get<4>(v); v += xor_get<8>(v); v += xor_get<16>(v);
+    return half_sum(v);
 }
 __device__ __forceinline__ float gelu_tanh(float z) {
     const float t = z * (0.044715f * z * z + 1.f);
@@ -85,9 +86,7 @@
     int ksplit; long ostride_ks;
     int amod, bdiv; long astride, bstride_m, bstride_n;
     int mode; float scale; bf16_t* O2;
-    const float* cw; const float* cb; float* zp; float* gv; float* vv;
-    const bf16_t* xs; float* outf; const float* gate; const float* gpost; float* xbuf; unsigned* pcnt;
-    bf16_t* qn; bf16_t* kall; bf16_t* vall;
+    KP pp; unsigned char* ws; int L, which;
     __device__ __forceinline__ const char* aptr(const Unit& u) const { return (const char*)(A + (size_t)(u.pm % amod) * astride + (size_t)u.ks * K); }
     __device__ __forceinline__ const char* bptr(const Unit& u) const { return (const char*)(B + (size_t)(u.pm / bdiv) * bstride_m + (size_t)u.pn * bstride_n + (size_t)u.ks * K); }
 };
@@ -103,6 +102,31 @@
     }
 };
 
+__device__ __forceinline__ void panel_rstd(float (&sq)[2][4], float* xbuf, unsigned* pcnt, const Unit& u, int wr, int wc, int fr, int fq, LAS unsigned char* lds) {
+    const int lane = fq * 16 + fr, wid = wr * 4 + wc, rl0 = wr * 64 + fr;
+    LAS float* part = (LAS float*)(lds + QKP_OFF);
+    LAS float* Srs = part + 1024;
+#pragma unroll
+    for (int ai = 0; ai < 2; ++ai)
+#pragma unroll
+        for (int m = 0; m < 4; ++m) { float t = sq[ai][m]; t += xor_get<16>(t); t = half_sum(t);
+            if (fq == 0) part[(rl0 + 128 * ai + 16 * m) * 4 + wc] = t; }
+    asm volatile("s_waitcnt lgkmcnt(0)" ::: "memory"); __builtin_amdgcn_s_barrier(); asm volatile("" ::: "memory");
+    const int prow = wid * 32 + (lane & 31);
+    if (lane < 32) { const f32x4 p4 = *(const LAS f32x4*)(part + prow * 4);
+        __hip_atomic_store(xbuf + ((size_t)u.pm * BM + prow) * 8 + u.pn, (p4[0] + p4[1]) + (p4[2] + p4[3]), __ATOMIC_RELAXED, __HIP_MEMORY_SCOPE_AGENT); }
+    asm volatile("s_waitcnt vmcnt(0)" ::: "memory");
+    if (lane == 0) __hip_atomic_fetch_add(pcnt + 64 * u.pm, 1u, __ATOMIC_RELAXED, __HIP_MEMORY_SCOPE_AGENT);
+    if (wid == 0) { unsigned sp = 0;
+        while ((unsigned)__builtin_amdgcn_readfirstlane((int)__hip_atomic_load(pcnt + 64 * u.pm, __ATOMIC_RELAXED, __HIP_MEMORY_SCOPE_AGENT)) < 64u) { __builtin_amdgcn_s_sleep(2); if (++sp > (1u << 16)) break; }
+        __builtin_amdgcn_fence(__ATOMIC_ACQUIRE, "agent"); }
+    asm volatile("s_waitcnt vmcnt(0) lgkmcnt(0)" ::: "memory"); __builtin_amdgcn_s_barrier(); asm volatile("" ::: "memory");
+    if (lane < 32) { const float* xb = xbuf + ((size_t)u.pm * BM + prow) * 8; float t = 0.f;
+#pragma unroll
+        for (int q = 0; q < 8; ++q) t += __hip_atomic_load(xb + q, __ATOMIC_RELAXED, __HIP_MEMORY_SCOPE_AGENT);
+        Srs[prow] = __builtin_amdgcn_rsqf(t * (1.f / DM) + EPS); }
+    asm volatile("s_waitcnt lgkmcnt(0)" ::: "memory"); __builtin_amdgcn_s_barrier(); asm volatile("" ::: "memory");
+}
 __device__ __forceinline__ void epilogue(const Job& J, const f32x4 (&acc)[2][2][4][2], const Unit& u, int wr, int wc, int fr, int fq, LAS unsigned char* lds, int upar) {
     asm volatile("" : "+v"(fr), "+v"(fq));
     const float sc = J.scale;
@@ -116,56 +140,81 @@
                 for (int bj = 0; bj < 2; ++bj) { const f32x4 v0 = acc[ai][bj][m][0] * sc, v1 = acc[ai][bj][m][1] * sc;
                     u32x4 w; w.x = cvt_pk_bf16(v0[0], v0[1]); w.y = cvt_pk_bf16(v0[2], v0[3]); w.z = cvt_pk_bf16(v1[0], v1[1]); w.w = cvt_pk_bf16(v1[2], v1[3]);
                     *(u32x4*)(rowp + bj * HALF) = w; } }
-    } else if (J.mode == 4) {
-        const int lane = fq * 16 + fr, wid = wr * 4 + wc, rl0 = wr * 64 + fr;
-        LAS float* part = (LAS float*)(lds + QKP_OFF);
-        LAS float* Srs = part + 1024;
+    } else if (J.mode == 4 || J.mode == 5) {
+        const int rl0 = wr * 64 + fr;
+        const LAS float* Srs = (const LAS float*)(lds + QKP_OFF) + 1024;
+        float sq[2][4];
 #pragma unroll
         for (int ai = 0; ai < 2; ++ai)
 #pragma unroll
-            for (int m = 0; m < 4; ++m) { float sq = 0.f;
+            for (int m = 0; m < 4; ++m) { float t = 0.f;
 #pragma unroll
                 for (int bj = 0; bj < 2; ++bj)
 #pragma unroll
-                    for (int n = 0; n < 2; ++n) { const f32x4 a = acc[ai][bj][m][n]; sq += (a[0] * a[0] + a[1] * a[1]) + (a[2] * a[2] + a[3] * a[3]); }
-                sq += __shfl_xor(sq, 16); sq += __shfl_xor(sq, 32);
-                if (fq == 0) part[(rl0 + 128 * ai + 16 * m) * 4 + wc] = sq; }
-        asm volatile("s_waitcnt lgkmcnt(0)" ::: "memory"); __builtin_amdgcn_s_barrier(); asm volatile("" ::: "memory");
-        const int prow = wid * 32 + (lane & 31);
-        if (lane < 32) { const f32x4 p4 = *(const LAS f32x4*)(part + prow * 4);
-            __hip_atomic_store(J.xbuf + ((size_t)u.pm * BM + prow) * 8 + u.pn, (p4[0] + p4[1]) + (p4[2] + p4[3]), __ATOMIC_RELAXED, __HIP_MEMORY_SCOPE_AGENT); }
-        asm volatile("s_waitcnt vmcnt(0)" ::: "memory");
-        if (lane == 0) __hip_atomic_fetch_add(J.pcnt + 64 * u.pm, 1u, __ATOMIC_RELAXED, __HIP_MEMORY_SCOPE_AGENT);
-        if (wid == 0) { unsigned sp = 0;
-            while ((unsigned)__builtin_amdgcn_readfirstlane((int)__hip_atomic_load(J.pcnt + 64 * u.pm, __ATOMIC_RELAXED, __HIP_MEMORY_SCOPE_AGENT)) < 64u) { __builtin_amdgcn_s_sleep(2); if (++sp > (1u << 16)) break; }
-            __builtin_amdgcn_fence(__ATOMIC_ACQUIRE, "agent"); }
-        asm volatile("s_waitcnt vmcnt(0) lgkmcnt(0)" ::: "memory"); __builtin_amdgcn_s_barrier(); asm volatile("" ::: "memory");
-        if (lane < 32) { const float* xb = J.xbuf + ((size_t)u.pm * BM + prow) * 8; float t = 0.f;
-#pragma unroll
-            for (int q = 0; q < 8; ++q) t += __hip_atomic_load(xb + q, __ATOMIC_RELAXED, __HIP_MEMORY_SCOPE_AGENT);
-            Srs[prow] = __builtin_amdgcn_rsqf(t * (1.f / DM) + EPS); }
-        asm volatile("s_waitcnt lgkmcnt(0)" ::: "memory"); __builtin_amdgcn_s_barrier(); asm volatile("" ::: "memory");
-        const int col0 = u.pn * BM + wc * 32 + 8 * fq;
-        const float* gt = J.gate + (size_t)(u.pm >> 3) * NMODC + col0; const float* gp = J.gpost + col0;
-        float gg[2][8];
-#pragma unroll
-        for (int bj = 0; bj < 2; ++bj)
+                    for (int n = 0; n < 2; ++n) { const f32x4 a = acc[ai][bj][m][n]; t += (a[0] * a[0] + a[1] * a[1]) + (a[2] * a[2] + a[3] * a[3]); }
+                sq[ai][m] = t; }
+        const int Lk = J.L, wh = J.which;
+        unsigned char* ws = J.ws; KP pp = J.pp; asm volatile("" : "+v"(ws));
+        const float* modL = (const float*)(ws + WS_MOD) + (size_t)Lk * 9 * NMODC;
+        const int bank = 4 * Lk + 2 * wh;
+        float* xbuf1 = (float*)(ws + WS_MODP) + (size_t)bank * (ML * 8); unsigned* pcnt1 = (unsigned*)ws + 4096 + bank * 4096;
+        const bf16_t* xs_in = (wh == 0 && Lk == 0) ? nullptr : (const bf16_t*)(ws + WS_XS);
+        panel_rstd(sq, xbuf1, pcnt1, u, wr, wc, fr, fq, lds);
+        const int col0 = u.pn * BM + wc * 32 + 8 * fq, mr = u.pm >> 3;
+        const float* gt = modL + (wh == 0 ? 2 : 5) * DM + (size_t)mr * NMODC + col0; const float* gp0 = pp->in[wh == 0 ? 7 : 9]; asm volatile("" : "+v"(gp0)); const float* gp = gp0 + Lk * DM + col0;
+#pragma unroll
+        for (int ai = 0; ai < 2; ++ai)
+#pragma unroll
+            for (int m = 0; m < 4; ++m) sq[ai][m] = 0.f;
+#pragma unroll
+        for (int bj = 0; bj < 2; ++bj) {
+            float gg[8];
 #pragma unroll
             for (int h = 0; h < 2; ++h) { const f32x4 a = *(const f32x4*)(gt + bj * HALF + 4 * h), b = *(const f32x4*)(gp + bj * HALF + 4 * h);
 #pragma unroll
-                for (int i = 0; i < 4; ++i) gg[bj][4 * h + i] = a[i] * b[i]; }
-#pragma unroll
-        for (int ai = 0; ai < 2; ++ai)
-#pragma unroll
-            for (int m = 0; m < 4; ++m) { const int r = rl0 + 128 * ai + 16 * m; const float rs = Srs[r]; const size_t off = ((size_t)u.pm * BM + r) * DM + col0;
-#pragma unroll
-                for (int bj = 0; bj < 2; ++bj) { const u32x4 xw = *(const u32x4*)(J.xs + off + bj * HALF);
-                    const f32x4 a0 = acc[ai][bj][m][0], a1 = acc[ai][bj][m][1];
-                    f32x4 o0, o1;
-                    o0[0] = bf_lo(xw.x) + gg[bj][0] * rs * a0[0]; o0[1] = bf_hi(xw.x) + gg[bj][1] * rs * a0[1]; o0[2] = bf_lo(xw.y) + gg[bj][2] * rs * a0[2]; o0[3] = bf_hi(xw.y) + gg[bj][3] * rs * a0[3];
-                    o1[0] = bf_lo(xw.z) + gg[bj][4] * rs * a1[0]; o1[1] = bf_hi(xw.z) + gg[bj][5] * rs * a1[1]; o1[2] = bf_lo(xw.w) + gg[bj][6] * rs * a1[2]; o1[3] = bf_hi(xw.w) + gg[bj][7] * rs * a1[3];
-                    *(f32x4*)(J.outf + off + bj * HALF) = o0; *(f32x4*)(J.outf + off + bj * HALF + 4) = o1; }
-                __builtin_amdgcn_sched_barrier(0); }
+                for (int i = 0; i < 4; ++i) gg[4 * h + i] = a[i] * b[i]; }
+#pragma unroll
+            for (int ai = 0; ai < 2; ++ai)
+#pragma unroll
+                for (int m = 0; m < 4; ++m) { const int r = rl0 + 128 * ai + 16 * m; const float rs = Srs[r]; const size_t off = ((size_t)u.pm * BM + r) * DM + col0 + bj * HALF;
+                    float x[8];
+                    if (xs_in) { const u32x4 xw = *(const u32x4*)(xs_in + off); x[0] = bf_lo(xw.x); x[1] = bf_hi(xw.x); x[2] = bf_lo(xw.y); x[3] = bf_hi(xw.y); x[4] = bf_lo(xw.z); x[5] = bf_hi(xw.z); x[6] = bf_lo(xw.w); x[7] = bf_hi(xw.w); }
+                    else { const float* xf = pp->in[0]; asm volatile("" : "+v"(xf)); const f32x4 a = *(const f32x4*)(xf + off), b = *(const f32x4*)(xf + off + 4); x[0] = a[0]; x[1] = a[1]; x[2] = a[2]; x[3] = a[3]; x[4] = b[0]; x[5] = b[1]; x[6] = b[2]; x[7] = b[3]; }
+#pragma unroll
+                    for (int e = 0; e < 8; ++e) x[e] += gg[e] * rs * acc[ai][bj][m][e >> 2][e & 3];
+                    if (J.mode == 4) { float* outf = pp->out; asm volatile("" : "+v"(outf)); *(f32x4*)(outf + off) = (f32x4){x[0], x[1], x[2], x[3]}; *(f32x4*)(outf + off + 4) = (f32x4){x[4], x[5], x[6], x[7]}; }
+                    else { u32x4 w; w.x = cvt_pk_bf16(x[0], x[1]); w.y = cvt_pk_bf16(x[2], x[3]); w.z = cvt_pk_bf16(x[4], x[5]); w.w = cvt_pk_bf16(x[6], x[7]);
+                        *(u32x4*)((bf16_t*)(ws + WS_XS) + off) = w;
+                        const float r0 = bf_lo(w.x), r1 = bf_hi(w.x), r2 = bf_lo(w.y), r3 = bf_hi(w.y), r4 = bf_lo(w.z), r5 = bf_hi(w.z), r6 = bf_lo(w.w), r7 = bf_hi(w.w);
+                        sq[ai][m] += (r0 * r0 + r1 * r1) + (r2 * r2 + r3 * r3) + (r4 * r4 + r5 * r5) + (r6 * r6 + r7 * r7); }
+                    __builtin_amdgcn_sched_barrier(0); }
+        }
+        if (J.mode == 5) {
+            panel_rstd(sq, xbuf1 + (size_t)(ML * 8), pcnt1 + 4096, u, wr, wc, fr, fq, lds);
+            const float* modN = wh == 0 ? modL + 3 * DM : modL + 9 * NMODC;
+            const float* sh = modN + (size_t)mr * NMODC + col0; const float* scl = sh + DM; const float* gpr0 = wh == 0 ? pp->in[8] + Lk * DM : pp->in[6] + (Lk + 1) * DM; asm volatile("" : "+v"(gpr0)); const float* gpr = gpr0 + col0;
+            bf16_t* Hout = (bf16_t*)(ws + (wh == 0 ? WS_MIX : WS_H));
+#pragma unroll
+            for (int bj = 0; bj < 2; ++bj) {
+                float gs[8], sv[8];
+#pragma unroll
+                for (int h = 0; h < 2; ++h) { const f32x4 a = *(const f32x4*)(gpr + bj * HALF + 4 * h), b = *(const f32x4*)(scl + bj * HALF + 4 * h), c = *(const f32x4*)(sh + bj * HALF + 4 * h);
+#pragma unroll
+                    for (int i = 0; i < 4; ++i) { gs[4 * h + i] = a[i] * (b[i] + 1.f); sv[4 * h + i] = c[i]; } }
+#pragma unroll
+                for (int ai = 0; ai < 2; ++ai)
+#pragma unroll
+                    for (int m = 0; m < 4; ++m) { const int r = rl0 + 128 * ai + 16 * m; const float rs = Srs[r]; const size_t off = ((size_t)u.pm * BM + r) * DM + col0 + bj * HALF;
+                        const u32x4 xw = *(const u32x4*)((const bf16_t*)(ws + WS_XS) + off);
+                        float xv[8]; xv[0] = bf_lo(xw.x); xv[1] = bf_hi(xw.x); xv[2] = bf_lo(xw.y); xv[3] = bf_hi(xw.y); xv[4] = bf_lo(xw.z); xv[5] = bf_hi(xw.z); xv[6] = bf_lo(xw.w); xv[7] = bf_hi(xw.w);
+                        float h[8];
+#pragma unroll
+                        for (int e = 0; e < 8; ++e) h[e] = xv[e] * rs * gs[e] + sv[e];
+                        u32x4 w; w.x = cvt_pk_bf16(h[0], h[1]); w.y = cvt_pk_bf16(h[2], h[3]); w.z = cvt_pk_bf16(h[4], h[5]); w.w = cvt_pk_bf16(h[6], h[7]);
+                        *(u32x4*)(Hout + off) = w;
+                        __builtin_amdgcn_sched_barrier(0); }
+            }
+        }
     } else if (J.mode == 3) {
         const bool lat = u.pm < 64, nrm = u.pn < 5;
         const int rl0 = wr * 64 + fr, cl = wc * 32 + 8 * fq;
@@ -178,7 +227,7 @@
 #pragma unroll
                     for (int bj = 0; bj < 2; ++bj) { const f32x4 a = acc[ai][bj][m][0], b = acc[ai][bj][m][1];
                         float sq = (a[0] * a[0] + a[1] * a[1]) + (a[2] * a[2] + a[3] * a[3]) + (b[0] * b[0] + b[1] * b[1]) + (b[2] * b[2] + b[3] * b[3]);
-                        sq += __shfl_xor(sq, 16); sq += __shfl_xor(sq, 32);
+                        sq += xor_get<16>(sq); sq = half_sum(sq);
                         if (fq == 0) part[(rl0 + 128 * ai + 16 * m) * 8 + bj * 4 + wc] = sq; }
             asm volatile("s_waitcnt lgkmcnt(0)" ::: "memory"); __builtin_amdgcn_s_barrier(); asm volatile("" ::: "memory");
         }
@@ -212,7 +261,7 @@
                         for (int i = 0; i < 4; ++i) { const float e0 = v[2 * i] * rs * gw[2 * i], o0 = v[2 * i + 1] * rs * gw[2 * i + 1];
                             v[2 * i] = e0 * cs[i] - o0 * sn[i]; v[2 * i + 1] = e0 * sn[i] + o0 * cs[i]; } }
                     u32x4 w; w.x = cvt_pk_bf16(v[0], v[1]); w.y = cvt_pk_bf16(v[2], v[3]); w.z = cvt_pk_bf16(v[4], v[5]); w.w = cvt_pk_bf16(v[6], v[7]);
-                    bf16_t* dst = u.pn < 4 ? J.qn + row * 1024 + (2 * u.pn + bj) * 128 + cl : (u.pn == 4 ? J.kall : J.vall) + kvrow * 256 + bj * 128 + cl;
+                    bf16_t* dst = u.pn < 4 ? (bf16_t*)(J.ws + WS_QN) + row * 1024 + (2 * u.pn + bj) * 128 + cl : (bf16_t*)(J.ws + (u.pn == 4 ? WS_KALL : WS_VALL)) + kvrow * 256 + bj * 128 + cl;
                     *(u32x4*)dst = w;
                 }
                 __builtin_amdgcn_sched_barrier(0);
@@ -255,9 +304,9 @@
             *(u32x4*)(orow + (size_t)j * FFN) = w;
             if ((j == 0 && fr == 0) || (j == 7 && fr == 15)) {
                 const size_t sb = (size_t)(u.pm * 4 + wr * 2 + (j == 7 ? 1 : 0)) * FFN + colg;
-                *(f32x4*)(J.zp + sb) = (f32x4){z[0].x, z[0].y, z[1].x, z[1].y}; *(f32x4*)(J.zp + sb + 4) = (f32x4){z[2].x, z[2].y, z[3].x, z[3].y};
-                *(f32x4*)(J.gv + sb) = acc[j >> 2][0][j & 3][0]; *(f32x4*)(J.gv + sb + 4) = acc[j >> 2][0][j & 3][1];
-                *(f32x4*)(J.vv + sb) = acc[j >> 2][1][j & 3][0]; *(f32x4*)(J.vv + sb + 4) = acc[j >> 2][1][j & 3][1];
+                *(f32x4*)((float*)(J.ws + WS_ZP) + sb) = (f32x4){z[0].x, z[0].y, z[1].x, z[1].y}; *(f32x4*)((float*)(J.ws + WS_ZP) + sb + 4) = (f32x4){z[2].x, z[2].y, z[3].x, z[3].y};
+                *(f32x4*)((float*)(J.ws + WS_GV) + sb) = acc[j >> 2][0][j & 3][0]; *(f32x4*)((float*)(J.ws + WS_GV) + sb + 4) = acc[j >> 2][0][j & 3][1];
+                *(f32x4*)((float*)(J.ws + WS_VV) + sb) = acc[j >> 2][1][j & 3][0]; *(f32x4*)((float*)(J.ws + WS_VV) + sb + 4) = acc[j >> 2][1][j & 3][1];
             }
         }
 #undef GP2
@@ -327,7 +376,7 @@
         if (has_next) PG8_FIXKS(nxt);
         if (g.mode == 2) {
             const int arr = wid >> 1;
-            const float* src = (arr < 3 ? g.cw + arr * FFN : g.cb) + cur.pn * 128 + (wid & 1) * 64 + lane;
+            const float* src = (arr < 3 ? g.pp->in[18] + (size_t)g.L * 3 * FFN + arr * FFN : g.pp->in[19] + (size_t)g.L * FFN) + cur.pn * 128 + (wid & 1) * 64 + lane;
             __builtin_amdgcn_global_load_lds((const unsigned*)src, (LAS unsigned*)(lds + CWL_OFF + (ui & 1) * 2048 + wid * 256), 4, 0, 0);
         }
         const char* nA = has_next ? g.aptr(nxt) : cA; const char* nB = has_next ? g.bptr(nxt) : cB;
@@ -634,14 +683,14 @@
 }
 
 struct RM {
-    int nrows;
+    int row0, nrows;
     const float* srcL; const float* srcC; const bf16_t* srcB; float* dstF; bf16_t* dstB;
     const bf16_t* y; const bf16_t* ysplit; const float* gate; const float* gpost;
     bf16_t* H; const float* gpre; const float* shift; const float* scale;
 };
 __device__ __forceinline__ void resid_mod(const RM& a, int G, const int tid, const int bid) {
     const int lane = tid & 63, gw = bid * NWAVES + (tid >> 6), NGW = G * NWAVES;
-    for (int row = gw; row < a.nrows; row += NGW) {
+    for (int row = a.row0 + gw; row < a.nrows; row += NGW) {
         const bool lat = row < ML; const int mr = lat ? row / SEQ : 8;
         f32x4 x[8];
         if (a.srcB) {
@@ -829,7 +878,7 @@
     (void)p_arg;
     extern __shared__ __attribute__((aligned(16))) unsigned char lds_raw[];
     cg::grid_group grid = cg::this_grid();
-    const int G = gridDim.x;
+    const int G_u = gridDim.x;
     const int wv_u = __builtin_amdgcn_readfirstlane((int)(threadIdx.x >> 6));
     {
         volatile LAS unsigned* st0 = (volatile LAS unsigned*)((LAS unsigned char*)lds_raw + 131072);
@@ -841,9 +890,10 @@
     constexpr int NSTEPS = 3 + 10 * DEPTH;
 #pragma unroll 1
     for (int step = 0; step < NSTEPS; ++step) {
-        unsigned zv; asm volatile("v_mov_b32 %0, 0" : "=v"(zv));
-        const int tid = wv_u * 64 + (int)__builtin_amdgcn_mbcnt_hi(~0u, __builtin_amdgcn_mbcnt_lo(~0u, zv));
+#define FRESH_TID() ({ unsigned zv_; asm volatile("v_mov_b32 %0, 0" : "=v"(zv_)); wv_u * 64 + (int)__builtin_amdgcn_mbcnt_hi(~0u, __builtin_amdgcn_mbcnt_lo(~0u, zv_)); })
+        const int tid = FRESH_TID();
         int bid = blockIdx.x; asm volatile("" : "+s"(bid));
+        int G = G_u; asm volatile("" : "+s"(G));
         KP pp = (KP)__builtin_amdgcn_kernarg_segment_ptr(); asm volatile("" : "+s"(pp));
         unsigned char* ws = pp->ws;
         LAS unsigned char* lds = (LAS unsigned char*)lds_raw;
@@ -857,18 +907,18 @@
         const bool lastL = (L == DEPTH - 1);
         const int mrows = lastL ? ML : MT;
         const float* modL = mod + (size_t)L * 9 * NMODC;
-        if (kind == ST_RM2 && lastL) continue;
+        if ((kind == ST_RM1 || kind == ST_RM2) && lastL) continue;
         int njobs = 0;
         if (kind == ST_P0) phase0(pp, lds, G, tid, bid);
         else if (kind == ST_P0B) phase0b(pp, G, tid, bid);
         else if (kind == ST_RM0 || kind == ST_RM1 || kind == ST_RM2) {
             RM a;
-            a.srcL = pp->in[0]; a.srcC = pp->in[2]; a.srcB = nullptr; a.dstF = nullptr; a.dstB = nullptr; a.y = nullptr; a.ysplit = nullptr; a.gate = nullptr; a.gpost = nullptr;
+            a.row0 = 0; a.srcL = pp->in[0]; a.srcC = pp->in[2]; a.srcB = nullptr; a.dstF = nullptr; a.dstB = nullptr; a.y = nullptr; a.ysplit = nullptr; a.gate = nullptr; a.gpost = nullptr;
             if (kind == ST_RM0) { a.nrows = MT; a.H = Hb; a.gpre = pp->in[6]; a.shift = mod; a.scale = mod + DM; }
-            else if (kind == ST_RM1) { a.nrows = mrows; a.srcB = L == 0 ? nullptr : XS; a.dstB = XS; a.y = MIX; a.ysplit = lastL ? nullptr : YPART; a.gate = modL + 2 * DM; a.gpost = pp->in[7] + L * DM;
-                a.H = Hb; a.gpre = pp->in[8] + L * DM; a.shift = modL + 3 * DM; a.scale = modL + 4 * DM; }
-            else { a.nrows = mrows; a.srcB = XS; a.dstB = lastL ? nullptr : XS; a.dstF = pp->out; a.y = MIX; a.ysplit = lastL ? nullptr : YPART; a.gate = modL + 5 * DM; a.gpost = pp->in[9] + L * DM;
-                a.H = lastL ? nullptr : Hb; a.gpre = pp->in[6] + (L + 1) * DM; a.shift = modL + 9 * NMODC; a.scale = modL + 9 * NMODC + DM; }
+            else if (kind == ST_RM1) { a.row0 = ML; a.nrows = MT; a.dstB = XS; a.y = MIX; a.ysplit = YPART; a.gate = modL + 2 * DM; a.gpost = pp->in[7] + L * DM;
+                a.H = MIX; a.gpre = pp->in[8] + L * DM; a.shift = modL + 3 * DM; a.scale = modL + 4 * DM; }
+            else { a.row0 = ML; a.nrows = MT; a.srcB = XS; a.dstB = XS; a.y = MIX; a.ysplit = YPART; a.gate = modL + 5 * DM; a.gpost = pp->in[9] + L * DM;
+                a.H = Hb; a.gpre = pp->in[6] + (L + 1) * DM; a.shift = modL + 9 * NMODC; a.scale = modL + 9 * NMODC + DM; }
             resid_mod(a, G, tid, bid);
         }
         else if (kind == ST_QK) { njobs = 1; }
@@ -899,9 +949,16 @@
         }
         else njobs = ((kind == ST_G2 || kind == ST_G4) && !lastL) ? 2 : 1;
 
+        if (kind == ST_G1) {
+            const int ts = FRESH_TID();
+            if (ts < 256) { const unsigned ti = (unsigned)ts & 127u; const float* qn_ = pp->in[11] + L * 128; const float* kn_ = pp->in[12] + L * 128;
+                float nv; if (ts < 128) nv = qn_[ti]; else nv = kn_[ti];
+                ((LAS float*)(lds + CWL_OFF))[ts] = nv; }
+        }
         for (int j = 0; j < njobs; ++j) {
-            pg8::Job J; J.ksplit = 1; J.ostride_ks = 0; J.amod = 1 << 30; J.bdiv = 1 << 30; J.bstride_m = 0; J.mode = 0; J.scale = 1.f; J.O2 = nullptr; J.cw = nullptr; J.cb = nullptr; J.zp = nullptr; J.gv = nullptr; J.vv = nullptr; J.qn = nullptr; J.kall = nullptr; J.vall = nullptr; J.xs = nullptr; J.outf = nullptr; J.gate = nullptr; J.gpost = nullptr; J.xbuf = nullptr; J.pcnt = nullptr;
-            if (kind == ST_G1) { J.A = Hb; J.lda = DM; J.B = (const bf16_t*)(ws + WS_WIN) + (size_t)L * INW * DM; J.ldb = DM; J.K = DM; J.nM = MT / 256; J.nN = INW / 256; J.O = Pb; J.ldc = INW; J.mode = 3; J.qn = Qn; J.kall = Kall; J.vall = Vall; }
+            const int tj = FRESH_TID();
+            pg8::Job J; J.ksplit = 1; J.ostride_ks = 0; J.amod = 1 << 30; J.bdiv = 1 << 30; J.bstride_m = 0; J.mode = 0; J.scale = 1.f; J.O2 = nullptr; J.pp = pp; J.ws = ws; J.L = L; J.which = 0;
+            if (kind == ST_G1) { J.A = Hb; J.lda = DM; J.B = (const bf16_t*)(ws + WS_WIN) + (size_t)L * INW * DM; J.ldb = DM; J.K = DM; J.nM = MT / 256; J.nN = INW / 256; J.O = Pb; J.ldc = INW; J.mode = 3; }
             else if (kind == ST_QK) { J.A = (const bf16_t*)(ws + WS_CWS) + (size_t)L * 8 * 256 * 128; J.lda = 128; J.B = Pb + QKVW; J.ldb = INW; J.K = 128; J.nM = 8; J.nN = mrows / 256;
                 J.bdiv = 1; J.bstride_m = 128; J.O = YTL; J.O2 = YTC; J.ldc = 0; J.mode = 1; }
             else if (kind == ST_ATT) {
@@ -911,20 +968,19 @@
                     J.O = fourO + (size_t)ML * 1024; J.ldc = 1024; J.scale = 0.005524271728019903f; }
             }
             else if (kind == ST_G2) { J.A = Hb; J.lda = DM; J.B = (const bf16_t*)(ws + WS_WOUT) + (size_t)L * DM * DM; J.ldb = DM; J.K = DM; J.nM = ML / 256; J.nN = DM / 256; J.O = MIX; J.ldc = DM;
-                if (j == 1) { J.A = Hb + (size_t)ML * DM; J.nM = MC / 256; J.ksplit = 4; J.K = DM / 4; J.O = YPART; J.ostride_ks = (long)MC * DM; } }
-            else if (kind == ST_G3) { J.A = Hb; J.lda = DM; J.B = (const bf16_t*)(ws + WS_WUP) + (size_t)L * UPW * DM; J.ldb = DM; J.K = DM; J.nM = mrows / 256; J.nN = UPW / 256; J.O = U; J.ldc = FFN; J.mode = 2;
-                J.cw = pp->in[18] + (size_t)L * 3 * FFN; J.cb = pp->in[19] + (size_t)L * FFN; J.zp = (float*)(ws + WS_ZP); J.gv = (float*)(ws + WS_GV); J.vv = (float*)(ws + WS_VV); }
+                if (j == 1) { J.A = Hb + (size_t)ML * DM; J.nM = MC / 256; J.ksplit = 4; J.K = DM / 4; J.O = YPART; J.ostride_ks = (long)MC * DM; }
+                else { J.mode = 5; J.which = 0; } }
+            else if (kind == ST_G3) { J.A = MIX; J.lda = DM; J.B = (const bf16_t*)(ws + WS_WUP) + (size_t)L * UPW * DM; J.ldb = DM; J.K = DM; J.nM = mrows / 256; J.nN = UPW / 256; J.O = U; J.ldc = FFN; J.mode = 2; }
             else { J.A = U; J.lda = FFN; J.B = (const bf16_t*)(ws + WS_WDN) + (size_t)L * DM * FFN; J.ldb = FFN; J.K = FFN; J.nM = ML / 256; J.nN = DM / 256; J.O = MIX; J.ldc = DM;
                 if (j == 1) { J.A = U + (size_t)ML * FFN; J.nM = MC / 256; J.ksplit = 4; J.K = FFN / 4; J.O = YPART; J.ostride_ks = (long)MC * DM; }
-                if (lastL) { J.mode = 4; J.xs = XS; J.outf = pp->out; J.gate = modL + 5 * DM; J.gpost = pp->in[9] + L * DM; J.xbuf = (float*)(ws + WS_MODP); J.pcnt = (unsigned*)ws + 4096; } }
+                else { J.mode = lastL ? 4 : 5; J.which = 1; } }
             J.astride = (long)256 * J.lda; J.bstride_n = (long)256 * J.ldb;
-            pg8::StaticOrder S; S.init(J.nM, J.nN * J.ksplit, G, bid); S.panel = (J.mode == 4);
-            if (kind == ST_G1 && tid < 256) ((LAS float*)(lds + CWL_OFF))[tid] = tid < 128 ? pp->in[11][L * 128 + tid] : pp->in[12][L * 128 + tid - 128];
+            pg8::StaticOrder S; S.init(J.nM, J.nN * J.ksplit, G, bid); S.panel = (J.mode == 4 || J.mode == 5);
             __syncthreads();
-            pg8::gemm_phase(lds, J, S, tid);
+            pg8::gemm_phase(lds, J, S, tj);
         }
         if (gridDim.y == 0x7fff) grid.sync();
-        { XcdBarrier xb; xb.bar = (unsigned*)ws; xb.x = xb_xcc_id(); xb.st = (volatile LAS unsigned*)(lds + 131072); xcd_barrier(xb, tid); }
+        { XcdBarrier xb; xb.bar = (unsigned*)ws; xb.x = xb_xcc_id(); xb.st = (volatile LAS unsigned*)(lds + 131072); xcd_barrier(xb, FRESH_TID()); }
     }
 }
 
@@ -940,7 +996,7 @@
         if (grid > cus * per_cu) grid = cus * per_cu;
     }
     if (grid < 0) return;
-    if (hipMemsetAsync(d_ws, 0, 65536, stream) != hipSuccess) { fprintf(stderr, "kernel_launch: hipMemsetAsync failed\n"); return; }
+    if (hipMemsetAsync(d_ws, 0, 262144, stream) != hipSuccess) { fprintf(stderr, "kernel_launch: hipMemsetAsync failed\n"); return; }
     Params p{};
     for (int i = 0; i < 21; ++i) p.in[i] = (const float*)d_in[i];
     p.out = (float*)d_out; p.ws = (unsigned char*)d_ws;
```

After: 3.793 ms. About the same (-1.2%).
